# Optimization experiments

Measured on AMD Instinct MI355X. Metric: run time of the kernel, lower is better.

The kernel has to match this reference:

```python
"""Hybrid bidirectional encoder block (1 layer), post-norm with DeepNorm residual scaling.

Inputs (see setup_inputs): x (BATCH, SEQ, D_MODEL) float32 plus per-layer parameters
stacked along a leading DEPTH axis. Output: (BATCH, SEQ, D_MODEL).

Per layer:
  z = x @ W_in  -> [pool input | lru input | lru gelu-gate | 2 merge-gate logits]
  branch A: multi-scale centred mean pooling (windows 2,4,8,16 over 4 channel groups,
            cumulative-sum form) minus identity, per-group linear map, per-channel scale
  branch B: centred width-4 depthwise conv -> bidirectional RG-LRU (separate gates/decay
            per direction, summed) -> * gelu(gate)
  m = sigmoid(gA) * (A @ W_pool_up) + sigmoid(gB) * (B @ W_lru_up);  mix = m @ W_out + b_out
  x = LN1(alpha * x + mix)
  x = LN2(alpha * x + squared-ReLU MLP(x))
"""
import jax, jax.numpy as jnp
from jax import lax

D_MODEL = 2048
BATCH = 2
SEQ = 4096
DEPTH = 1

POOL_WIDTH = D_MODEL
POOL_WINDOWS = (2, 4, 8, 16)
N_POOL_GROUPS = len(POOL_WINDOWS)
POOL_GROUP_WIDTH = POOL_WIDTH // N_POOL_GROUPS
LRU_WIDTH = D_MODEL
LRU_BLOCK = 256
N_LRU_HEADS = LRU_WIDTH // LRU_BLOCK
CONV_WIDTH = 4
LRU_C = 8.0
N_DIRS = 2
N_BRANCHES = 2
D_FF = 4 * D_MODEL
IN_WIDTH = POOL_WIDTH + 2 * LRU_WIDTH + N_BRANCHES * D_MODEL
DN_ALPHA = (2.0 * DEPTH) ** 0.25
DN_BETA = (8.0 * DEPTH) ** -0.25
LN_EPS = 1e-5


def layer_norm(x, g, b):
    xf = x.astype(jnp.float32)
    mu = jnp.mean(xf, axis=-1, keepdims=True)
    xc = xf - mu
    var = jnp.mean(xc * xc, axis=-1, keepdims=True)
    y = xc * lax.rsqrt(var + LN_EPS) * g.astype(jnp.float32) + b.astype(jnp.float32)
    return y.astype(x.dtype)


def multiscale_pool(u, pool_w, pool_scale):
    B, S, P = u.shape
    uf = u.astype(jnp.float32)
    csum = jnp.pad(jnp.cumsum(uf, axis=1), ((0, 0), (1, 0), (0, 0)))
    t = jnp.arange(S)
    outs = []
    for g, w in enumerate(POOL_WINDOWS):
        lo = jnp.clip(t - w // 2, 0, S)
        hi = jnp.clip(t + w // 2, 0, S)
        sl = slice(g * POOL_GROUP_WIDTH, (g + 1) * POOL_GROUP_WIDTH)
        c = csum[:, :, sl]
        mean = (c[:, hi] - c[:, lo]) / (hi - lo).astype(jnp.float32)[None, :, None]
        outs.append(mean - uf[:, :, sl])
    d = jnp.stack(outs, axis=2)
    y = jnp.einsum('bsgi,gio->bsgo', d, pool_w.astype(jnp.float32)).reshape(B, S, P)
    return (y * pool_scale.astype(jnp.float32)).astype(u.dtype)


def centred_depthwise_conv(u, w, b):
    S = u.shape[1]
    left = CONV_WIDTH // 2
    right = CONV_WIDTH - 1 - left
    up = jnp.pad(u, ((0, 0), (left, right), (0, 0)))
    y = b
    for k in range(CONV_WIDTH):
        y = y + up[:, k:k + S, :] * w[k]
    return y


def _lin_combine(p, q):
    a1, b1 = p
    a2, b2 = q
    return a1 * a2, a2 * b1 + b2


def rg_lru(xc, wa, ba, wx, bx, lam, reverse):
    B, S, R = xc.shape
    xf = xc.astype(jnp.float32)
    xh = xf.reshape(B, S, N_LRU_HEADS, LRU_BLOCK)
    r = jax.nn.sigmoid(jnp.einsum('bshi,hio->bsho', xh, wa.astype(jnp.float32)).reshape(B, S, R) + ba.astype(jnp.float32))
    i = jax.nn.sigmoid(jnp.einsum('bshi,hio->bsho', xh, wx.astype(jnp.float32)).reshape(B, S, R) + bx.astype(jnp.float32))
    log_a = -LRU_C * jax.nn.softplus(-lam.astype(jnp.float32)) * r
    a = jnp.exp(log_a)
    inp = jnp.sqrt(-jnp.expm1(2.0 * log_a)) * (i * xf)
    _, h = lax.associative_scan(_lin_combine, (a, inp), axis=1, reverse=reverse)
    return h


def hybrid_mixer(x, w_in, pool_w, pool_scale, conv_w, conv_b, lru_wa, lru_ba, lru_wx, lru_bx,
                 lru_lambda, w_pool_up, w_lru_up, w_out, b_out):
    B, S, D = x.shape
    z = jnp.einsum('bsd,de->bse', x, w_in)
    o1 = POOL_WIDTH
    o2 = o1 + LRU_WIDTH
    o3 = o2 + LRU_WIDTH
    u_pool, u_lru, u_gate, g_logits = z[..., :o1], z[..., o1:o2], z[..., o2:o3], z[..., o3:]
    y_pool = multiscale_pool(u_pool, pool_w, pool_scale)
    xc = centred_depthwise_conv(u_lru, conv_w, conv_b)
    h = (rg_lru(xc, lru_wa[0], lru_ba[0], lru_wx[0], lru_bx[0], lru_lambda[0], False)
         + rg_lru(xc, lru_wa[1], lru_ba[1], lru_wx[1], lru_bx[1], lru_lambda[1], True))
    y_lru = h.astype(x.dtype) * jax.nn.gelu(u_gate)
    g = jax.nn.sigmoid(g_logits.astype(jnp.float32)).astype(x.dtype).reshape(B, S, N_BRANCHES, D)
    m = (g[:, :, 0] * jnp.einsum('bsp,pd->bsd', y_pool, w_pool_up)
         + g[:, :, 1] * jnp.einsum('bsr,rd->bsd', y_lru, w_lru_up))
    return jnp.einsum('bsd,de->bse', m, w_out) + b_out


def sq_relu_mlp(x, w1, b1, w2, b2):
    hdn = jnp.square(jax.nn.relu(jnp.einsum('bsd,df->bsf', x, w1) + b1))
    return jnp.einsum('bsf,fd->bsd', hdn, w2) + b2


def setup_inputs(seed: int = 0) -> dict:
    key = jax.random.key(seed)
    ks = jax.random.split(key, 24)
    f32 = jnp.float32
    L, D, P, R = DEPTH, D_MODEL, POOL_WIDTH, LRU_WIDTH
    nrm = lambda k, shape, s: jax.random.normal(k, shape, f32) * s
    a_base = jax.random.uniform(ks[10], (L, N_DIRS, R), f32, minval=0.9, maxval=0.999)
    s = a_base ** (1.0 / LRU_C)
    lam = jnp.log(s) - jnp.log1p(-s)
    return {
        "x": nrm(ks[0], (BATCH, SEQ, D), 1.0),
        "w_in": nrm(ks[1], (L, D, IN_WIDTH), D ** -0.5),
        "pool_w": nrm(ks[2], (L, N_POOL_GROUPS, POOL_GROUP_WIDTH, POOL_GROUP_WIDTH), POOL_GROUP_WIDTH ** -0.5),
        "pool_scale": 1.0 + nrm(ks[3], (L, P), 0.1),
        "conv_w": nrm(ks[4], (L, CONV_WIDTH, R), CONV_WIDTH ** -0.5),
        "conv_b": nrm(ks[5], (L, R), 0.01),
        "lru_wa": nrm(ks[6], (L, N_DIRS, N_LRU_HEADS, LRU_BLOCK, LRU_BLOCK), LRU_BLOCK ** -0.5),
        "lru_ba": nrm(ks[7], (L, N_DIRS, R), 0.01),
        "lru_wx": nrm(ks[8], (L, N_DIRS, N_LRU_HEADS, LRU_BLOCK, LRU_BLOCK), LRU_BLOCK ** -0.5),
        "lru_bx": nrm(ks[9], (L, N_DIRS, R), 0.01),
        "lru_lambda": lam,
        "w_pool_up": nrm(ks[11], (L, P, D), DN_BETA * P ** -0.5),
        "w_lru_up": nrm(ks[12], (L, R, D), DN_BETA * R ** -0.5),
        "w_out": nrm(ks[13], (L, D, D), DN_BETA * D ** -0.5),
        "b_out": nrm(ks[14], (L, D), 0.01),
        "ln1_g": 1.0 + nrm(ks[15], (L, D), 0.1),
        "ln1_b": nrm(ks[16], (L, D), 0.01),
        "w_ff1": nrm(ks[17], (L, D, D_FF), D ** -0.5),
        "b_ff1": nrm(ks[18], (L, D_FF), 0.01),
        "w_ff2": nrm(ks[19], (L, D_FF, D), DN_BETA * D_FF ** -0.5),
        "b_ff2": nrm(ks[20], (L, D), 0.01),
        "ln2_g": 1.0 + nrm(ks[21], (L, D), 0.1),
        "ln2_b": nrm(ks[22], (L, D), 0.01),
    }


def reference(x, w_in, pool_w, pool_scale, conv_w, conv_b, lru_wa, lru_ba, lru_wx, lru_bx,
              lru_lambda, w_pool_up, w_lru_up, w_out, b_out, ln1_g, ln1_b,
              w_ff1, b_ff1, w_ff2, b_ff2, ln2_g, ln2_b):
    for l in range(DEPTH):
        mix = hybrid_mixer(x, w_in[l], pool_w[l], pool_scale[l], conv_w[l], conv_b[l],
                           lru_wa[l], lru_ba[l], lru_wx[l], lru_bx[l], lru_lambda[l],
                           w_pool_up[l], w_lru_up[l], w_out[l], b_out[l])
        x = layer_norm(DN_ALPHA * x + mix, ln1_g[l], ln1_b[l])
        ff = sq_relu_mlp(x, w_ff1[l], b_ff1[l], w_ff2[l], b_ff2[l])
        x = layer_norm(DN_ALPHA * x + ff, ln2_g[l], ln2_b[l])
    return x
```

## Files before the change

### kernel.hip

```cpp
#include <hip/hip_runtime.h>
#include <hip/hip_cooperative_groups.h>
#include <cstdio>
#include <cstdint>
namespace cg = cooperative_groups;

#ifndef MK_N_LAUNCHES
#define MK_N_LAUNCHES 1
#endif

namespace pg8 {
#define PG8_LAS __attribute__((address_space(3)))
typedef unsigned short bf16_t;
typedef short bf16x8 __attribute__((ext_vector_type(8)));
typedef float f32x4 __attribute__((ext_vector_type(4)));
typedef float f32x2 __attribute__((ext_vector_type(2)));
typedef unsigned u32x4 __attribute__((ext_vector_type(4)));
typedef unsigned u32x2 __attribute__((ext_vector_type(2)));
constexpr int BM = 256, BK = 64, HALF = 128, HTB = HALF * BK * 2, STAGE_BYTES = 8 * HTB, NXCD = 8, WGM = 8;

__host__ __device__ __forceinline__ int lds_byte(int r, int c) { const int st = (r >> 4) * 2 + (c >> 5), rr = r & 15, cc = c & 31, ob = rr * 64 + cc * 2; return st * 1024 + (ob ^ (((ob >> 9) & 1) << 5)); }
__host__ __device__ __forceinline__ void stage_rc(int b, int& R, int& C) { const int st = b / 1024, sb = b % 1024, swz = sb ^ (((sb >> 9) & 1) << 5); R = (st >> 1) * 16 + swz / 64; C = (st & 1) * 32 + (swz % 64) / 2; }
__host__ __device__ __forceinline__ int perm32(int rho) { const int n = rho >> 4, i = rho & 15; return 8 * (i >> 2) + 4 * n + (i & 3); }

struct Unit { int pm, pn; };
struct Gemm { const bf16_t* A; const bf16_t* Bt; int lda, ldb, nt, adiv, astride; };

struct StaticOrder {
    int nM, nN, nwg, G, c;
    __device__ void init(int nM_, int nN_, int G_, int c_) { nM = nM_; nN = nN_; nwg = nM * nN; G = G_; c = c_; }
    __device__ bool next(int i, Unit& u) const {
        const long L = (long)i * G + c; if (L >= nwg) return false;
        int wgid = (int)L; { const int q = nwg / NXCD, r = nwg % NXCD, xcd = wgid % NXCD, off = wgid / NXCD; wgid = (xcd < r ? xcd * (q + 1) : r * (q + 1) + (xcd - r) * q) + off; }
        const int nig = WGM * nN, gid = wgid / nig, fm = gid * WGM, gsz = (nM - fm) < WGM ? (nM - fm) : WGM;
        u.pm = fm + ((wgid % nig) % gsz); u.pn = (wgid % nig) / gsz; return true;
    }
};

__device__ __forceinline__ unsigned cvt_pk_bf16(float lo, float hi) { unsigned r; asm volatile("v_cvt_pk_bf16_f32 %0, %1, %2" : "=v"(r) : "v"(lo), "v"(hi)); return r; }
__device__ __forceinline__ float bf_lo(unsigned w) { return __builtin_bit_cast(float, w << 16); }
__device__ __forceinline__ float bf_hi(unsigned w) { return __builtin_bit_cast(float, w & 0xffff0000u); }
__device__ __forceinline__ float fsigmoid(float v) { return __builtin_amdgcn_rcpf(1.0f + __builtin_amdgcn_exp2f(-1.44269504f * v)); }
__device__ __forceinline__ float gelu_tanh(float v) { const float y = v * (1.0f + 0.044715f * v * v); return v * __builtin_amdgcn_rcpf(1.0f + __builtin_amdgcn_exp2f(-2.30220819f * y)); }
template <int CTRL> __device__ __forceinline__ float dpp(float old, float src) {
    return __builtin_bit_cast(float, __builtin_amdgcn_update_dpp(__builtin_bit_cast(int, old), __builtin_bit_cast(int, src), CTRL, 0xf, 0xf, false));
}
#define EPI_BAR() do { asm volatile("s_waitcnt lgkmcnt(0)" ::: "memory"); __builtin_amdgcn_s_barrier(); asm volatile("" ::: "memory"); } while (0)

typedef f32x4 Acc[2][2][4][2];
constexpr int MT = 8192, DM = 2048;

struct EpiZ {
    static constexpr bool PERM = true, MID = false;
    bf16_t* Z0;
    __device__ __forceinline__ void operator()(Acc& acc, const Unit& u, int wr, int wc, int fr, int fq, PG8_LAS unsigned char*) const {
        const int region = u.pn >> 3;
        bf16_t* base = Z0 + (size_t)region * ((size_t)MT * DM) + (size_t)(u.pm * BM + wr * 64 + fr) * DM + (u.pn & 7) * BM + wc * 32 + 8 * fq;
#pragma unroll
        for (int ai = 0; ai < 2; ++ai)
#pragma unroll
            for (int m = 0; m < 4; ++m) { bf16_t* rowp = base + (size_t)(ai * HALF + m * 16) * DM;
#pragma unroll
                for (int bj = 0; bj < 2; ++bj) { f32x4 v0 = acc[ai][bj][m][0], v1 = acc[ai][bj][m][1];
                    if (region == 2) {
#pragma unroll
                        for (int e = 0; e < 4; ++e) { v0[e] = gelu_tanh(v0[e]); v1[e] = gelu_tanh(v1[e]); }
                    } else if (region >= 3) {
#pragma unroll
                        for (int e = 0; e < 4; ++e) { v0[e] = fsigmoid(v0[e]); v1[e] = fsigmoid(v1[e]); }
                    }
                    u32x4 w; w.x = cvt_pk_bf16(v0[0], v0[1]); w.y = cvt_pk_bf16(v0[2], v0[3]); w.z = cvt_pk_bf16(v1[0], v1[1]); w.w = cvt_pk_bf16(v1[2], v1[3]);
                    *(u32x4*)(rowp + bj * HALF) = w; } }
    }
};
template <int MODE> struct EpiB {
    static constexpr bool PERM = true, MID = false;
    bf16_t* O; int ldc; const float* vec;
    __device__ __forceinline__ void operator()(Acc& acc, const Unit& u, int wr, int wc, int fr, int fq, PG8_LAS unsigned char*) const {
        const int col0 = u.pn * BM + wc * 32 + 8 * fq;
        f32x4 bv[2][2];
#pragma unroll
        for (int bj = 0; bj < 2; ++bj)
#pragma unroll
            for (int n = 0; n < 2; ++n) bv[bj][n] = *(const f32x4*)(vec + col0 + bj * HALF + 4 * n);
        bf16_t* base = O + (size_t)(u.pm * BM + wr * 64 + fr) * ldc + col0;
#pragma unroll
        for (int ai = 0; ai < 2; ++ai)
#pragma unroll
            for (int m = 0; m < 4; ++m) { bf16_t* rowp = base + (size_t)(ai * HALF + m * 16) * ldc;
#pragma unroll
                for (int bj = 0; bj < 2; ++bj) { f32x4 v0, v1;
                    if (MODE == 0) { v0 = acc[ai][bj][m][0] * bv[bj][0]; v1 = acc[ai][bj][m][1] * bv[bj][1]; }
                    else { v0 = acc[ai][bj][m][0] + bv[bj][0]; v1 = acc[ai][bj][m][1] + bv[bj][1];
#pragma unroll
                        for (int e = 0; e < 4; ++e) { const float a = fmaxf(v0[e], 0.f), b = fmaxf(v1[e], 0.f); v0[e] = a * a; v1[e] = b * b; } }
                    u32x4 w; w.x = cvt_pk_bf16(v0[0], v0[1]); w.y = cvt_pk_bf16(v0[2], v0[3]); w.z = cvt_pk_bf16(v1[0], v1[1]); w.w = cvt_pk_bf16(v1[2], v1[3]);
                    *(u32x4*)(rowp + bj * HALF) = w; } }
    }
};
struct EpiMerge {
    static constexpr bool PERM = true, MID = true;
    const bf16_t* GA; const bf16_t* GB; bf16_t* O;
    __device__ __forceinline__ void mid(Acc& acc, const Unit& u, int wr, int wc, int fr, int fq) const {
        const size_t off0 = (size_t)(u.pm * BM + wr * 64 + fr) * DM + u.pn * BM + wc * 32 + 8 * fq;
#pragma unroll
        for (int ai = 0; ai < 2; ++ai)
#pragma unroll
            for (int m = 0; m < 4; ++m) {
#pragma unroll
                for (int bj = 0; bj < 2; ++bj) { const size_t off = off0 + (size_t)(ai * HALF + m * 16) * DM + bj * HALF;
                    const u32x4 a = *(const u32x4*)(GA + off), b = *(const u32x4*)(GB + off);
                    f32x4 r0, r1;
                    r0[0] = bf_lo(a.x) * __builtin_amdgcn_rcpf(bf_lo(b.x)); r0[1] = bf_hi(a.x) * __builtin_amdgcn_rcpf(bf_hi(b.x));
                    r0[2] = bf_lo(a.y) * __builtin_amdgcn_rcpf(bf_lo(b.y)); r0[3] = bf_hi(a.y) * __builtin_amdgcn_rcpf(bf_hi(b.y));
                    r1[0] = bf_lo(a.z) * __builtin_amdgcn_rcpf(bf_lo(b.z)); r1[1] = bf_hi(a.z) * __builtin_amdgcn_rcpf(bf_hi(b.z));
                    r1[2] = bf_lo(a.w) * __builtin_amdgcn_rcpf(bf_lo(b.w)); r1[3] = bf_hi(a.w) * __builtin_amdgcn_rcpf(bf_hi(b.w));
                    acc[ai][bj][m][0] *= r0; acc[ai][bj][m][1] *= r1; }
                asm volatile("" ::: "memory"); }
    }
    __device__ __forceinline__ void operator()(Acc& acc, const Unit& u, int wr, int wc, int fr, int fq, PG8_LAS unsigned char*) const {
        const size_t off0 = (size_t)(u.pm * BM + wr * 64 + fr) * DM + u.pn * BM + wc * 32 + 8 * fq;
#pragma unroll
        for (int ai = 0; ai < 2; ++ai)
#pragma unroll
            for (int m = 0; m < 4; ++m) {
#pragma unroll
                for (int bj = 0; bj < 2; ++bj) { const size_t off = off0 + (size_t)(ai * HALF + m * 16) * DM + bj * HALF;
                    const u32x4 b = *(const u32x4*)(GB + off);
                    const f32x4 v0 = acc[ai][bj][m][0], v1 = acc[ai][bj][m][1];
                    u32x4 w; w.x = cvt_pk_bf16(v0[0] * bf_lo(b.x), v0[1] * bf_hi(b.x)); w.y = cvt_pk_bf16(v0[2] * bf_lo(b.y), v0[3] * bf_hi(b.y));
                    w.z = cvt_pk_bf16(v1[0] * bf_lo(b.z), v1[1] * bf_hi(b.z)); w.w = cvt_pk_bf16(v1[2] * bf_lo(b.w), v1[3] * bf_hi(b.w));
                    *(u32x4*)(O + off) = w; }
                asm volatile("" ::: "memory"); }
    }
};
struct EpiRes {
    static constexpr bool PERM = false, MID = false;
    const float* base; float* out; const float* bias; float alpha;
    __device__ __forceinline__ void operator()(Acc& acc, const Unit& u, int wr, int wc, int fr, int fq, PG8_LAS unsigned char*) const {
        const int col0 = u.pn * BM + wc * 32 + 4 * fq;
        f32x4 bv[2][2];
#pragma unroll
        for (int bj = 0; bj < 2; ++bj)
#pragma unroll
            for (int n = 0; n < 2; ++n) bv[bj][n] = *(const f32x4*)(bias + col0 + bj * HALF + n * 16);
        const size_t off0 = (size_t)(u.pm * BM + wr * 64 + fr) * DM + col0;
#pragma unroll
        for (int ai = 0; ai < 2; ++ai)
#pragma unroll
            for (int m = 0; m < 4; ++m) { const size_t off = off0 + (size_t)(ai * HALF + m * 16) * DM;
#pragma unroll
                for (int bj = 0; bj < 2; ++bj)
#pragma unroll
                    for (int n = 0; n < 2; ++n) { const f32x4 bs = *(const f32x4*)(base + off + bj * HALF + n * 16);
                        *(f32x4*)(out + off + bj * HALF + n * 16) = bs * alpha + acc[ai][bj][m][n] + bv[bj][n]; }
                asm volatile("" ::: "memory"); }
    }
};
#define GATE_SCAN(SHIFT, a, b) do { float ap_, bp_; \
    ap_ = dpp<SHIFT + 1>(1.0f, a); bp_ = dpp<SHIFT + 1>(0.0f, b); b = a * bp_ + b; a = a * ap_; \
    ap_ = dpp<SHIFT + 2>(1.0f, a); bp_ = dpp<SHIFT + 2>(0.0f, b); b = a * bp_ + b; a = a * ap_; \
    ap_ = dpp<SHIFT + 4>(1.0f, a); bp_ = dpp<SHIFT + 4>(0.0f, b); b = a * bp_ + b; a = a * ap_; \
    ap_ = dpp<SHIFT + 8>(1.0f, a); bp_ = dpp<SHIFT + 8>(0.0f, b); b = a * bp_ + b; a = a * ap_; } while (0)
template <int PASS> struct EpiGate {
    static constexpr bool PERM = false, MID = false;
    const bf16_t* XC; const bf16_t* GG; bf16_t* YY; const float* BA; const float* BX; const float* KC; f32x2* AGG;
    __device__ __forceinline__ void operator()(Acc& acc, const Unit& u, int wr, int wc, int fr, int fq, PG8_LAS unsigned char* ldsx) const {
        const int tid = (wr * 4 + wc) * 64 + fq * 16 + fr;
        const int chb = u.pn * 64, cl = wc * 16 + fq * 4, ch0 = chb + cl;
        PG8_LAS float* GS = (PG8_LAS float*)ldsx;
        if (PASS == 2) {
            const int s = tid >> 7, d = (tid >> 6) & 1, c = tid & 63;
            const int sg = u.pm * 4 + s, b0 = sg & ~63;
            const f32x2* ag = AGG + (size_t)d * DM + chb + c;
            float cy = 0.f;
            if (d == 0) { for (int p = b0; p < sg; ++p) { const f32x2 ah = ag[(size_t)p * (2 * DM)]; cy = ah.x * cy + ah.y; } }
            else { for (int p = b0 + 63; p > sg; --p) { const f32x2 ah = ag[(size_t)p * (2 * DM)]; cy = ah.x * cy + ah.y; } }
            GS[tid] = cy;
            EPI_BAR();
        }
        const unsigned rbase = (unsigned)((u.pm * BM + wr * 64 + fr) * DM + ch0);
#define GATE_ELEM(ai, d) do { \
            int cho_ = (d) * DM + ch0; asm volatile("" : "+v"(cho_)); \
            const f32x4 ba_ = *(const f32x4*)(BA + cho_), bx_ = *(const f32x4*)(BX + cho_), kc_ = *(const f32x4*)(KC + cho_); \
            _Pragma("unroll") for (int m = 0; m < 4; ++m) { \
                unsigned xoff = rbase + (unsigned)(((ai) * HALF + m * 16) * DM); asm volatile("" : "+v"(xoff)); \
                const u32x2 xw = *(const u32x2*)(XC + xoff); \
                f32x4 xv; xv[0] = bf_lo(xw.x); xv[1] = bf_hi(xw.x); xv[2] = bf_lo(xw.y); xv[3] = bf_hi(xw.y); \
                _Pragma("unroll") for (int e = 0; e < 4; ++e) { \
                    const float r = fsigmoid(acc[ai][d][m][0][e] + ba_[e]); \
                    const float ig = fsigmoid(acc[ai][d][m][1][e] + bx_[e]); \
                    const float a = __builtin_amdgcn_exp2f(kc_[e] * r); \
                    const float sq = __builtin_amdgcn_sqrtf(fmaxf(1.0f - a * a, 0.f)); \
                    acc[ai][d][m][0][e] = a; acc[ai][d][m][1][e] = sq * (ig * xv[e]); } \
                asm volatile("" ::: "memory"); __builtin_amdgcn_sched_barrier(0); } } while (0)
#pragma unroll
        for (int ai = 0; ai < 2; ++ai) {
            const int s = 2 * ai + wr;
            f32x4 cf = (f32x4){0.f, 0.f, 0.f, 0.f}, cb = cf, Af = (f32x4){1.f, 1.f, 1.f, 1.f}, Ab = Af;
            GATE_ELEM(ai, 0);
            if (PASS == 2) cf = *(const PG8_LAS f32x4*)(GS + (s * 2 + 0) * 64 + cl);
#pragma unroll
            for (int m = 0; m < 4; ++m) {
#pragma unroll
                for (int e = 0; e < 4; ++e) {
                    float a = acc[ai][0][m][0][e], b = acc[ai][0][m][1][e];
                    GATE_SCAN(0x110, a, b);
                    const float h = a * cf[e] + b;
                    acc[ai][0][m][1][e] = h; cf[e] = dpp<0x15F>(0.f, h);
                    if (PASS == 1) Af[e] *= dpp<0x15F>(0.f, a);
                }
                __builtin_amdgcn_sched_barrier(0);
            }
            GATE_ELEM(ai, 1);
            if (PASS == 2) cb = *(const PG8_LAS f32x4*)(GS + (s * 2 + 1) * 64 + cl);
#pragma unroll
            for (int m = 3; m >= 0; --m) {
                f32x4 hb;
#pragma unroll
                for (int e = 0; e < 4; ++e) {
                    float a = acc[ai][1][m][0][e], b = acc[ai][1][m][1][e];
                    GATE_SCAN(0x100, a, b);
                    const float h = a * cb[e] + b;
                    hb[e] = h; cb[e] = dpp<0x150>(0.f, h);
                    if (PASS == 1) Ab[e] *= dpp<0x150>(0.f, a);
                }
                if (PASS == 2) {
                    unsigned goff = rbase + (unsigned)((ai * HALF + m * 16) * DM); asm volatile("" : "+v"(goff));
                    const unsigned yoff = 2u * goff - (unsigned)ch0 + (unsigned)DM;
                    const u32x2 gw = *(const u32x2*)(GG + goff);
                    f32x4 gv; gv[0] = bf_lo(gw.x); gv[1] = bf_hi(gw.x); gv[2] = bf_lo(gw.y); gv[3] = bf_hi(gw.y);
                    const f32x4 y = (acc[ai][0][m][1] + hb) * gv;
                    u32x2 w; w.x = cvt_pk_bf16(y[0], y[1]); w.y = cvt_pk_bf16(y[2], y[3]);
                    *(u32x2*)(YY + yoff) = w;
                }
                asm volatile("" ::: "memory"); __builtin_amdgcn_sched_barrier(0);
            }
            if (PASS == 1) {
                f32x2* ag = AGG + (size_t)(u.pm * 4 + s) * (2 * DM) + ch0;
                if (fr == 15) { *(f32x4*)(ag) = (f32x4){Af[0], cf[0], Af[1], cf[1]}; *(f32x4*)(ag + 2) = (f32x4){Af[2], cf[2], Af[3], cf[3]}; }
                if (fr == 0) { *(f32x4*)(ag + DM) = (f32x4){Ab[0], cb[0], Ab[1], cb[1]}; *(f32x4*)(ag + DM + 2) = (f32x4){Ab[2], cb[2], Ab[3], cb[3]}; }
            }
        }
    }
};

template <class Epi>
__device__ __forceinline__ void gemm_phase(PG8_LAS unsigned char* lds, const Gemm g, const StaticOrder& S, const Epi& E) {
    const int tid = threadIdx.x, wid = __builtin_amdgcn_readfirstlane(tid >> 6), lane = tid & 63, wr = wid >> 2, wc = wid & 3, fr = lane & 15, fq = lane >> 4;
    const int nt = g.nt;
    unsigned voffA[2], voffB[2];
#pragma unroll
    for (int i = 0; i < 2; ++i) { int R, C; stage_rc(tid * 16 + i * 8192, R, C); const int Rb = Epi::PERM ? ((R & ~31) + perm32(R & 31)) : R;
        voffA[i] = (unsigned)(R * g.lda + C) * 2u; voffB[i] = (unsigned)(Rb * g.ldb + C) * 2u; }
    const size_t kstep = (size_t)(BK * 2);
    const size_t hstepA = (size_t)HALF * g.lda * 2, hstepB = (size_t)HALF * g.ldb * 2;
    const unsigned ldsw = (unsigned)wid * 1024u;
    const int aoff = lds_byte(wr * 64 + fr, fq * 8), boff = lds_byte(wc * 32 + fr, fq * 8);
    PG8_LAS unsigned char* ldsx = lds + STAGE_BYTES;
#define PG8_UA(u) ((const char*)g.A + ((size_t)(u).pm * BM * g.lda + (size_t)((u).pn / g.adiv) * g.astride) * 2)
#define PG8_UB(u) ((const char*)g.Bt + (size_t)(u).pn * BM * g.ldb * 2)
#define PG8_SA(b, h) (((b) * 2 + (h)) * HTB)
#define PG8_SB(b, h) ((4 + (b) * 2 + (h)) * HTB)
#define PG8_STAGE(bufoff, gbase, voff) do { _Pragma("unroll") for (int _i = 0; _i < 2; ++_i) \
        __builtin_amdgcn_global_load_lds((const unsigned*)((const char*)(gbase) + (voff)[_i]), (PG8_LAS unsigned*)(lds + (bufoff) + ldsw + _i * 8192), 16, 0, 0); } while (0)
#define PG8_LDA(dst, b, h) do { _Pragma("unroll") for (int m = 0; m < 4; ++m) _Pragma("unroll") for (int k = 0; k < 2; ++k) dst[m][k] = *(const PG8_LAS bf16x8*)(lds + PG8_SA(b, h) + aoff + m * 2048 + k * 1024); } while (0)
#define PG8_LDB(dst, b, h) do { _Pragma("unroll") for (int n = 0; n < 2; ++n) _Pragma("unroll") for (int k = 0; k < 2; ++k) dst[n][k] = *(const PG8_LAS bf16x8*)(lds + PG8_SB(b, h) + boff + n * 2048 + k * 1024); } while (0)
#define PG8_MMA(ai, bj, At, Bt) do { __builtin_amdgcn_s_setprio(1); _Pragma("unroll") for (int m = 0; m < 4; ++m) _Pragma("unroll") for (int n = 0; n < 2; ++n) _Pragma("unroll") for (int k = 0; k < 2; ++k) \
        acc[ai][bj][m][n] = __builtin_amdgcn_mfma_f32_16x16x32_bf16(Bt[n][k], At[m][k], acc[ai][bj][m][n], 0, 0, 0); __builtin_amdgcn_s_setprio(0); } while (0)
#define PG8_WAIT_V(n) asm volatile("s_waitcnt vmcnt(" #n ")" ::: "memory")
#define PG8_WAIT_L(n) asm volatile("s_waitcnt lgkmcnt(" #n ")" ::: "memory")
#define PG8_BAR __builtin_amdgcn_s_barrier()
#define PG8_SCHED __builtin_amdgcn_sched_barrier(0)
    Unit cur, nxt; int ui = 0;
    if (!S.next(0, cur)) return;
    Acc acc;
#pragma unroll
    for (int a = 0; a < 2; ++a)
#pragma unroll
        for (int b = 0; b < 2; ++b)
#pragma unroll
            for (int m = 0; m < 4; ++m)
#pragma unroll
                for (int n = 0; n < 2; ++n) acc[a][b][m][n] = (f32x4){0.f, 0.f, 0.f, 0.f};
    bf16x8 At[4][2], B0[2][2], B1[2][2];
    const char* cA = PG8_UA(cur); const char* cB = PG8_UB(cur);
    PG8_STAGE(PG8_SB(0, 0), cB, voffB); PG8_STAGE(PG8_SB(0, 1), cB + hstepB, voffB); PG8_STAGE(PG8_SA(0, 0), cA, voffA); PG8_STAGE(PG8_SA(0, 1), cA + hstepA, voffA);
    if (wr == 1) PG8_BAR;
    PG8_WAIT_V(2); PG8_BAR;
    PG8_STAGE(PG8_SB(1, 0), cB + kstep, voffB); PG8_STAGE(PG8_SA(1, 0), cA + kstep, voffA); PG8_STAGE(PG8_SB(1, 1), cB + hstepB + kstep, voffB);
    PG8_WAIT_V(6); PG8_BAR;
    for (;;) {
        const bool has_next = S.next(ui + 1, nxt);
        const char* nA = has_next ? PG8_UA(nxt) : cA; const char* nB = has_next ? PG8_UB(nxt) : cB;
        for (int t = 0; t < nt; t += 2) {
            if constexpr (Epi::MID) { if (t == (nt >> 1)) { int fr_ = fr, fq_ = fq; asm volatile("" : "+v"(fr_), "+v"(fq_)); E.mid(acc, cur, wr, wc, fr_, fq_); } }
            const bool last = (t == nt - 2);
            const char* a1 = cA + (size_t)(t + 1) * kstep;
            const char* a2 = last ? nA : cA + (size_t)(t + 2) * kstep; const char* b2 = last ? nB : cB + (size_t)(t + 2) * kstep;
            const char* a3 = a2 + kstep; const char* b3 = b2 + kstep;
            PG8_LDB(B0, 0, 0); PG8_LDB(B1, 0, 1); PG8_SCHED; PG8_LDA(At, 0, 0); PG8_STAGE(PG8_SA(1, 1), a1 + hstepA, voffA);
            PG8_WAIT_V(8); PG8_WAIT_L(0); PG8_BAR; PG8_MMA(0, 0, At, B0); PG8_MMA(0, 1, At, B1); PG8_BAR; PG8_SCHED;
            PG8_LDA(At, 0, 1); PG8_STAGE(PG8_SB(0, 0), b2, voffB); PG8_STAGE(PG8_SB(0, 1), b2 + hstepB, voffB); PG8_STAGE(PG8_SA(0, 0), a2, voffA);
            PG8_WAIT_V(8); PG8_WAIT_L(0); PG8_BAR; PG8_MMA(1, 0, At, B0); PG8_MMA(1, 1, At, B1); PG8_BAR; PG8_SCHED;
            PG8_LDB(B0, 1, 0); PG8_LDB(B1, 1, 1); PG8_SCHED; PG8_LDA(At, 1, 0); PG8_STAGE(PG8_SA(0, 1), a2 + hstepA, voffA);
            PG8_WAIT_V(8); PG8_WAIT_L(0); PG8_BAR; PG8_MMA(0, 0, At, B0); PG8_MMA(0, 1, At, B1); PG8_BAR; PG8_SCHED;
            PG8_LDA(At, 1, 1); PG8_STAGE(PG8_SB(1, 0), b3, voffB); PG8_STAGE(PG8_SB(1, 1), b3 + hstepB, voffB); PG8_STAGE(PG8_SA(1, 0), a3, voffA);
            PG8_WAIT_V(8); PG8_WAIT_L(0); PG8_BAR; PG8_MMA(1, 0, At, B0); PG8_MMA(1, 1, At, B1); PG8_BAR; PG8_SCHED;
        }
        if (wr == 0) PG8_BAR;
        asm volatile("" ::: "memory"); __builtin_amdgcn_sched_barrier(0);
        { int fr_ = fr, fq_ = fq; asm volatile("" : "+v"(fr_), "+v"(fq_)); E(acc, cur, wr, wc, fr_, fq_, ldsx); }
        if (!has_next) break;
#pragma unroll
        for (int a = 0; a < 2; ++a)
#pragma unroll
            for (int b = 0; b < 2; ++b)
#pragma unroll
                for (int m = 0; m < 4; ++m)
#pragma unroll
                    for (int n = 0; n < 2; ++n) acc[a][b][m][n] = (f32x4){0.f, 0.f, 0.f, 0.f};
        cur = nxt; cA = nA; cB = nB; ++ui;
        if (wr == 1) PG8_BAR;
    }
    PG8_WAIT_V(0);
    PG8_BAR;
#undef PG8_UA
#undef PG8_UB
#undef PG8_SA
#undef PG8_SB
#undef PG8_STAGE
#undef PG8_LDA
#undef PG8_LDB
#undef PG8_MMA
#undef PG8_WAIT_V
#undef PG8_WAIT_L
#undef PG8_BAR
#undef PG8_SCHED
}
}

using pg8::bf16_t; using pg8::f32x4; using pg8::f32x2; using pg8::u32x4; using pg8::u32x2;
#define LAS __attribute__((address_space(3)))
constexpr int MT = 8192, DM = 2048, SEQ = 4096, NIN = 10240, FF = 8192;
constexpr float DN_ALPHA = 1.189207115002721f, LN_EPS = 1e-5f;
constexpr size_t MiB = 1u << 20;
constexpr size_t WS_BAR = 65536, WS_BAR_BYTES = 16384;
constexpr size_t WS_KC = 0, WS_AGG = 296 * MiB;
constexpr size_t WS_WIN = 2 * MiB, WS_XB = 42 * MiB, WS_POOLT = 74 * MiB, WS_WG = 76 * MiB, WS_WUP = 80 * MiB, WS_WOUT = 96 * MiB;
constexpr size_t WS_Z = 104 * MiB;
constexpr size_t WS_UP = WS_Z, WS_UL = WS_Z + 32 * MiB, WS_GG = WS_Z + 64 * MiB, WS_GA = WS_Z + 96 * MiB, WS_GB = WS_Z + 128 * MiB;
constexpr size_t WS_D = 264 * MiB, WS_XC = 34 * MiB, WS_W1 = 2 * MiB;
constexpr size_t WS_YY = 104 * MiB, WS_MB = 264 * MiB, WS_V1 = 168 * MiB;
constexpr size_t WS_X1 = 232 * MiB, WS_X1B = 34 * MiB, WS_W2 = 66 * MiB, WS_H = 104 * MiB, WS_V2 = 2 * MiB;
constexpr size_t WS_END = 320 * MiB;
constexpr int LDS_BYTES = 147456, LDS_MISC = 131072 + 12288;
constexpr int NPHASE = 11;


#define XB_TMO      128
#define XB_XCNT(j)  (256  + 64 * (j))
#define XB_XSUB(j)  (1280 + 64 * (j))
#define XB_XGEN(j)  (2304 + 64 * (j))
#define XB_TOP      3328
#define XB_TOPGEN   3392
#define XCD_BAR_WORDS 3456
#define XB_SPIN_CAP (1u << 18)
__device__ __forceinline__ unsigned xb_ld(unsigned* p)              { return __hip_atomic_load(p, __ATOMIC_RELAXED, __HIP_MEMORY_SCOPE_AGENT); }
__device__ __forceinline__ unsigned xb_add(unsigned* p, unsigned v) { return __hip_atomic_fetch_add(p, v, __ATOMIC_RELAXED, __HIP_MEMORY_SCOPE_AGENT); }
__device__ __forceinline__ unsigned xb_xcc_id() { return (unsigned)__builtin_amdgcn_s_getreg((3 << 11) | 20) & 0xFu; }
#define XB_SPIN(cond, bar) do { unsigned _sp = 0; while (cond) { __builtin_amdgcn_s_sleep(1); \
    if ((++_sp & 255u) == 0u) { if (xb_ld(&(bar)[XB_TMO])) break; if (_sp > XB_SPIN_CAP) { atomicAdd(&(bar)[XB_TMO], 1u); break; } } } } while (0)
struct XcdBarrier { unsigned* bar; unsigned x; volatile LAS unsigned* st; };
__device__ __forceinline__ XcdBarrier xcd_barrier_post(unsigned* bar, volatile LAS unsigned* st) {
    XcdBarrier b; b.bar = bar; b.x = xb_xcc_id(); b.st = st;
    if (threadIdx.x == 0) (void)xb_add(&bar[XB_XCNT(b.x)], 1u);
    return b;
}
__device__ __forceinline__ void xcd_barrier_complete(unsigned* bar, unsigned x, unsigned& nloc, unsigned& nx) {
    const unsigned G = gridDim.x * gridDim.y * gridDim.z;
    unsigned sum, cnt, mine, sp = 0u;
    for (;;) {
        sum = 0u; cnt = 0u; mine = 0u;
#pragma unroll
        for (unsigned j = 0; j < 16; ++j) { const unsigned c = xb_ld(&bar[XB_XCNT(j)]); sum += c; cnt += (c > 0u) ? 1u : 0u; mine = (j == x) ? c : mine; }
        if (sum == G) break;
        __builtin_amdgcn_s_sleep(1);
        if ((++sp & 255u) == 0u) { if (xb_ld(&bar[XB_TMO])) break; if (sp > XB_SPIN_CAP) { atomicAdd(&bar[XB_TMO], 1u); break; } }
    }
    nloc = mine > 0u ? mine : 1u; nx = cnt > 0u ? cnt : 1u;
}
__device__ __forceinline__ void xcd_barrier(const XcdBarrier& b) {
    asm volatile("s_waitcnt vmcnt(0)" ::: "memory");
    __syncthreads();
    if (threadIdx.x == 0) {
        unsigned* bar = b.bar;
        __builtin_amdgcn_s_waitcnt(0);
        unsigned nloc = b.st[0], nx = b.st[1];
        if (nloc == 0u) { xcd_barrier_complete(bar, b.x, nloc, nx); b.st[0] = nloc; b.st[1] = nx; }
        const unsigned old = xb_add(&bar[XB_XSUB(b.x)], 1u);
        const unsigned gen = old / nloc;
        if (old + 1u == (gen + 1u) * nloc) {
            __builtin_amdgcn_fence(__ATOMIC_RELEASE, "agent");
            asm volatile("s_waitcnt vmcnt(0)" ::: "memory");
            const unsigned og = xb_add(&bar[XB_TOP], 1u);
            const unsigned tg = og / nx;
            if (og + 1u == (tg + 1u) * nx) xb_add(&bar[XB_TOPGEN], 1u);
            else XB_SPIN(xb_ld(&bar[XB_TOPGEN]) == tg, bar);
            __builtin_amdgcn_fence(__ATOMIC_ACQUIRE, "agent");
            xb_add(&bar[XB_XGEN(b.x)], 1u);
            asm volatile("s_waitcnt vmcnt(0)" ::: "memory");
        } else {
            XB_SPIN(xb_ld(&bar[XB_XGEN(b.x)]) == gen, bar);
            __builtin_amdgcn_fence(__ATOMIC_ACQUIRE, "agent");
            asm volatile("s_waitcnt vmcnt(0)" ::: "memory");
        }
    }
    __syncthreads();
}

__device__ __forceinline__ float wave_sum(float v) {
#pragma unroll
    for (int o = 1; o < 64; o <<= 1) v += __shfl_xor(v, o);
    return v;
}
__device__ __forceinline__ void transpose_item(const float* S, int lds_, bf16_t* Dst, int ldd, int k0, int n0, int mode, int dgoff, LAS float* scr, int lane) {
    {
        const int kr = lane >> 4, nc = (lane & 15) * 4;
        const float* sp = S + (size_t)(k0 + kr) * lds_ + n0 + nc;
#pragma unroll
        for (int i = 0; i < 16; ++i) { const f32x4 v = *(const f32x4*)(sp + (size_t)(4 * i) * lds_); LAS float* d = scr + (4 * i + kr) * 65 + nc; d[0] = v[0]; d[1] = v[1]; d[2] = v[2]; d[3] = v[3]; }
    }
    asm volatile("s_waitcnt lgkmcnt(0)" ::: "memory");
#pragma unroll
    for (int j = 0; j < 8; ++j) {
        const int q = j * 64 + lane, n = q >> 3, c = q & 7;
        const LAS float* s = scr + (8 * c) * 65 + n;
        u32x4 o; o.x = pg8::cvt_pk_bf16(s[0], s[65]); o.y = pg8::cvt_pk_bf16(s[130], s[195]); o.z = pg8::cvt_pk_bf16(s[260], s[325]); o.w = pg8::cvt_pk_bf16(s[390], s[455]);
        const int nn = n0 + n;
        const int row = mode == 0 ? nn : ((nn >> 6) * 256 + dgoff + ((nn & 63) >> 4) * 32 + (nn & 15));
        *(u32x4*)(Dst + (size_t)row * ldd + k0 + 8 * c) = o;
    }
    asm volatile("s_waitcnt lgkmcnt(0)" ::: "memory");
}
__device__ __forceinline__ void transpose_matrix(const float* S, int K, int N, bf16_t* Dst, int ldd, int it, LAS float* scr, int lane) {
    const int nblk = N >> 6, kb = it / nblk, nb = it % nblk;
    transpose_item(S, N, Dst, ldd, kb * 64, nb * 64, 0, 0, scr, lane);
}

struct Args {
    const float *x, *w_in, *pool_w, *pool_scale, *conv_w, *conv_b, *lru_wa, *lru_ba, *lru_wx, *lru_bx, *lru_lambda, *w_pool_up, *w_lru_up, *w_out, *b_out,
        *ln1_g, *ln1_b, *w_ff1, *b_ff1, *w_ff2, *b_ff2, *ln2_g, *ln2_b;
    float* out; unsigned char* ws; int ph_lo, ph_hi;
};

__device__ __forceinline__ void ln_rows(const float* V, const float* g, const float* b, float* outf, bf16_t* outb, int gw, int NGW, int lane) {
    for (int row = gw; row < MT; row += NGW) {
        const f32x4* vr = (const f32x4*)(V + (size_t)row * DM) + lane;
        f32x4 v[8]; float s = 0.f;
#pragma unroll
        for (int j = 0; j < 8; ++j) { v[j] = vr[64 * j]; s += (v[j][0] + v[j][1]) + (v[j][2] + v[j][3]); }
        const float mean = wave_sum(s) * (1.f / DM); float s2 = 0.f;
#pragma unroll
        for (int j = 0; j < 8; ++j) { v[j] = v[j] - mean; s2 += (v[j][0] * v[j][0] + v[j][1] * v[j][1]) + (v[j][2] * v[j][2] + v[j][3] * v[j][3]); }
        const float rstd = 1.0f / sqrtf(wave_sum(s2) * (1.f / DM) + LN_EPS);
#pragma unroll
        for (int j = 0; j < 8; ++j) {
            const f32x4 gg = *((const f32x4*)g + lane + 64 * j), bb = *((const f32x4*)b + lane + 64 * j);
            const f32x4 y = v[j] * rstd * gg + bb;
            *((f32x4*)(outf + (size_t)row * DM) + lane + 64 * j) = y;
            if (outb) { u32x2 w; w.x = pg8::cvt_pk_bf16(y[0], y[1]); w.y = pg8::cvt_pk_bf16(y[2], y[3]); *((u32x2*)(outb + (size_t)row * DM) + lane + 64 * j) = w; }
        }
    }
}

__global__ void __launch_bounds__(512, 2) fwd_kernel(Args a) {
    extern __shared__ __attribute__((aligned(16))) unsigned char lds_raw[];
    LAS unsigned char* lds = (LAS unsigned char*)lds_raw;
    const int G = gridDim.x, bx = blockIdx.x;
#define THREAD_IDS() int tid = threadIdx.x; asm volatile("" : "+v"(tid)); const int lane = tid & 63, wave = __builtin_amdgcn_readfirstlane(tid >> 6); \
    const int gw = bx * 8 + wave, NGW = G * 8, gt = bx * 512 + tid, NT = G * 512; LAS float* scr = (LAS float*)(lds + wave * 16640); (void)lane; (void)gw; (void)NGW; (void)gt; (void)NT; (void)scr
    unsigned char* ws = a.ws;
    bf16_t* WinT = (bf16_t*)(ws + WS_WIN); bf16_t* XB = (bf16_t*)(ws + WS_XB); bf16_t* PoolT = (bf16_t*)(ws + WS_POOLT); bf16_t* WgT = (bf16_t*)(ws + WS_WG);
    bf16_t* WupT = (bf16_t*)(ws + WS_WUP); bf16_t* WoutT = (bf16_t*)(ws + WS_WOUT); bf16_t* W1T = (bf16_t*)(ws + WS_W1); bf16_t* W2T = (bf16_t*)(ws + WS_W2);
    bf16_t* Z0 = (bf16_t*)(ws + WS_Z); bf16_t* UP = (bf16_t*)(ws + WS_UP); bf16_t* UL = (bf16_t*)(ws + WS_UL); bf16_t* GGb = (bf16_t*)(ws + WS_GG);
    bf16_t* GAb = (bf16_t*)(ws + WS_GA); bf16_t* GBb = (bf16_t*)(ws + WS_GB);
    bf16_t* Db = (bf16_t*)(ws + WS_D); bf16_t* XCb = (bf16_t*)(ws + WS_XC); bf16_t* YY = (bf16_t*)(ws + WS_YY); bf16_t* Mb = (bf16_t*)(ws + WS_MB);
    float* V1 = (float*)(ws + WS_V1); float* X1 = (float*)(ws + WS_X1); bf16_t* X1B = (bf16_t*)(ws + WS_X1B); bf16_t* Hb = (bf16_t*)(ws + WS_H); float* V2 = (float*)(ws + WS_V2);
    float* KC = (float*)(ws + WS_KC); f32x2* AGG = (f32x2*)(ws + WS_AGG);
    const int lo = a.ph_lo, hi = a.ph_hi;
    if (lo < 0) cg::this_grid().sync();
    volatile LAS unsigned* misc = (volatile LAS unsigned*)(lds + LDS_MISC);
    if (threadIdx.x < 2) misc[threadIdx.x] = 0u;
    __syncthreads();
    const XcdBarrier gbar = xcd_barrier_post((unsigned*)(ws + WS_BAR), misc);
#ifndef PH_MASK
#define PH_MASK 0x7ff
#endif
#define IN(k) (((PH_MASK >> (k)) & 1) && lo <= (k) && (k) < hi)
#define SEAM(k) do { if (IN(k) && IN((k) + 1)) xcd_barrier(gbar); } while (0)

    if (IN(0)) {
        THREAD_IDS();
        constexpr int I_IN = 32 * 160, I_POOL = 4 * 64, I_G = 32 * 16, I_UP = 1024, I_OUT = 1024;
        constexpr int NITEMS = I_IN + I_POOL + I_G + 2 * I_UP + I_OUT;
        for (int it = gw; it < NITEMS; it += NGW) {
            int r = it;
            if (r < I_IN) { transpose_matrix(a.w_in, DM, NIN, WinT, DM, r, scr, lane); continue; } r -= I_IN;
            if (r < I_POOL) { const int g = r >> 6; transpose_matrix(a.pool_w + (size_t)g * 512 * 512, 512, 512, PoolT + (size_t)g * 512 * 512, 512, r & 63, scr, lane); continue; } r -= I_POOL;
            if (r < I_G) { const int mat = r >> 4, sub = r & 15, h = mat & 7, gate = (mat >> 3) & 1, dir = mat >> 4;
                const float* S = (gate ? a.lru_wx : a.lru_wa) + (size_t)(dir * 8 + h) * 256 * 256;
                transpose_item(S, 256, WgT + (size_t)h * 4 * 256 * 256, 256, (sub >> 2) * 64, (sub & 3) * 64, 1, 128 * dir + 16 * gate, scr, lane); continue; } r -= I_G;
            if (r < I_UP) { transpose_matrix(a.w_pool_up, DM, DM, WupT, 2 * DM, r, scr, lane); continue; } r -= I_UP;
            if (r < I_UP) { transpose_matrix(a.w_lru_up, DM, DM, WupT + DM, 2 * DM, r, scr, lane); continue; } r -= I_UP;
            transpose_matrix(a.w_out, DM, DM, WoutT, DM, r, scr, lane);
        }
        for (int i = gt; i < MT * DM / 8; i += NT) {
            const f32x4 v0 = *((const f32x4*)a.x + 2 * (size_t)i), v1 = *((const f32x4*)a.x + 2 * (size_t)i + 1);
            u32x4 w; w.x = pg8::cvt_pk_bf16(v0[0], v0[1]); w.y = pg8::cvt_pk_bf16(v0[2], v0[3]); w.z = pg8::cvt_pk_bf16(v1[0], v1[1]); w.w = pg8::cvt_pk_bf16(v1[2], v1[3]);
            *((u32x4*)XB + i) = w;
        }
        if (gt < 2 * DM) KC[gt] = -8.0f * 1.44269504f * log1pf(expf(-a.lru_lambda[gt]));
    }
    SEAM(0);
    if (IN(1)) {
        pg8::Gemm g{XB, WinT, DM, DM, DM / 64, 1, 0}; pg8::StaticOrder S; S.init(32, NIN / 256, G, bx);
        pg8::EpiZ E{Z0};
        pg8::gemm_phase<pg8::EpiZ>(lds, g, S, E);
    }
    SEAM(1);
    if (IN(2)) {
        THREAD_IDS();
        for (int item = gt; item < 512 * 512; item += NT) {
            const int chunk = item & 511, run = item >> 9;
            const int row0 = run * 16, t0 = row0 & (SEQ - 1), rowb = row0 - t0;
            if (chunk < 256) {
                const int c0 = chunk * 8, h = 1 << (chunk >> 6);
                const bf16_t* U = UP + (size_t)rowb * DM + c0;
                float sum[8];
#pragma unroll
                for (int e = 0; e < 8; ++e) sum[e] = 0.f;
                for (int s = t0 - h; s < t0 + h; ++s) if (s >= 0 && s < SEQ) { const u32x4 w = *(const u32x4*)(U + (size_t)s * DM);
                    sum[0] += pg8::bf_lo(w.x); sum[1] += pg8::bf_hi(w.x); sum[2] += pg8::bf_lo(w.y); sum[3] += pg8::bf_hi(w.y); sum[4] += pg8::bf_lo(w.z); sum[5] += pg8::bf_hi(w.z); sum[6] += pg8::bf_lo(w.w); sum[7] += pg8::bf_hi(w.w); }
                for (int i = 0; i < 16; ++i) {
                    const int t = t0 + i; const int lo_ = t - h < 0 ? 0 : t - h, hi_ = t + h > SEQ ? SEQ : t + h;
                    const float inv = 1.0f / (float)(hi_ - lo_);
                    const u32x4 w = *(const u32x4*)(U + (size_t)t * DM);
                    u32x4 o;
                    o.x = pg8::cvt_pk_bf16(sum[0] * inv - pg8::bf_lo(w.x), sum[1] * inv - pg8::bf_hi(w.x)); o.y = pg8::cvt_pk_bf16(sum[2] * inv - pg8::bf_lo(w.y), sum[3] * inv - pg8::bf_hi(w.y));
                    o.z = pg8::cvt_pk_bf16(sum[4] * inv - pg8::bf_lo(w.z), sum[5] * inv - pg8::bf_hi(w.z)); o.w = pg8::cvt_pk_bf16(sum[6] * inv - pg8::bf_lo(w.w), sum[7] * inv - pg8::bf_hi(w.w));
                    *(u32x4*)(Db + (size_t)(rowb + t) * DM + c0) = o;
                    if (t + h < SEQ) { const u32x4 q = *(const u32x4*)(U + (size_t)(t + h) * DM);
                        sum[0] += pg8::bf_lo(q.x); sum[1] += pg8::bf_hi(q.x); sum[2] += pg8::bf_lo(q.y); sum[3] += pg8::bf_hi(q.y); sum[4] += pg8::bf_lo(q.z); sum[5] += pg8::bf_hi(q.z); sum[6] += pg8::bf_lo(q.w); sum[7] += pg8::bf_hi(q.w); }
                    if (t - h >= 0) { const u32x4 q = *(const u32x4*)(U + (size_t)(t - h) * DM);
                        sum[0] -= pg8::bf_lo(q.x); sum[1] -= pg8::bf_hi(q.x); sum[2] -= pg8::bf_lo(q.y); sum[3] -= pg8::bf_hi(q.y); sum[4] -= pg8::bf_lo(q.z); sum[5] -= pg8::bf_hi(q.z); sum[6] -= pg8::bf_lo(q.w); sum[7] -= pg8::bf_hi(q.w); }
                }
            } else {
                const int c0 = (chunk - 256) * 8;
                const bf16_t* U = UL + (size_t)rowb * DM + c0;
                f32x4 w0[4], w1[4];
#pragma unroll
                for (int k = 0; k < 4; ++k) { w0[k] = *(const f32x4*)(a.conv_w + k * DM + c0); w1[k] = *(const f32x4*)(a.conv_w + k * DM + c0 + 4); }
                const f32x4 b0 = *(const f32x4*)(a.conv_b + c0), b1 = *(const f32x4*)(a.conv_b + c0 + 4);
                const u32x4 zz = (u32x4){0u, 0u, 0u, 0u};
                u32x4 r0 = (t0 - 2 >= 0) ? *(const u32x4*)(U + (size_t)(t0 - 2) * DM) : zz;
                u32x4 r1 = (t0 - 1 >= 0) ? *(const u32x4*)(U + (size_t)(t0 - 1) * DM) : zz;
                u32x4 r2 = *(const u32x4*)(U + (size_t)t0 * DM);
                for (int i = 0; i < 16; ++i) {
                    const int t = t0 + i;
                    const u32x4 r3 = (t + 1 < SEQ) ? *(const u32x4*)(U + (size_t)(t + 1) * DM) : zz;
                    f32x4 y0 = b0, y1 = b1;
#define CONV_TAP(rk, k) do { y0 += (f32x4){pg8::bf_lo(rk.x), pg8::bf_hi(rk.x), pg8::bf_lo(rk.y), pg8::bf_hi(rk.y)} * w0[k]; y1 += (f32x4){pg8::bf_lo(rk.z), pg8::bf_hi(rk.z), pg8::bf_lo(rk.w), pg8::bf_hi(rk.w)} * w1[k]; } while (0)
                    CONV_TAP(r0, 0); CONV_TAP(r1, 1); CONV_TAP(r2, 2); CONV_TAP(r3, 3);
#undef CONV_TAP
                    u32x4 o; o.x = pg8::cvt_pk_bf16(y0[0], y0[1]); o.y = pg8::cvt_pk_bf16(y0[2], y0[3]); o.z = pg8::cvt_pk_bf16(y1[0], y1[1]); o.w = pg8::cvt_pk_bf16(y1[2], y1[3]);
                    *(u32x4*)(XCb + (size_t)(rowb + t) * DM + c0) = o;
                    r0 = r1; r1 = r2; r2 = r3;
                }
            }
        }
        for (int it = gw; it < 32 * 128; it += NGW) transpose_matrix(a.w_ff1, DM, FF, W1T, DM, it, scr, lane);
    }
    SEAM(2);
    if (IN(3)) {
        { pg8::Gemm g{Db, PoolT, DM, 512, 8, 2, 512}; pg8::StaticOrder S; S.init(32, 8, G, bx);
          pg8::EpiB<0> E{YY, 2 * DM, a.pool_scale};
          pg8::gemm_phase<pg8::EpiB<0>>(lds, g, S, E); }
        { pg8::Gemm g{XCb, WgT, DM, 256, 4, 4, 256}; pg8::StaticOrder S; S.init(32, 32, G, bx);
          pg8::EpiGate<1> E{XCb, GGb, YY, a.lru_ba, a.lru_bx, KC, AGG};
          pg8::gemm_phase<pg8::EpiGate<1>>(lds, g, S, E); }
    }
    SEAM(3);
    if (IN(4)) {
        pg8::Gemm g{XCb, WgT, DM, 256, 4, 4, 256}; pg8::StaticOrder S; S.init(32, 32, G, bx);
        pg8::EpiGate<2> E{XCb, GGb, YY, a.lru_ba, a.lru_bx, KC, AGG};
        pg8::gemm_phase<pg8::EpiGate<2>>(lds, g, S, E);
    }
    SEAM(4);
    if (IN(5)) {
        pg8::Gemm g{YY, WupT, 2 * DM, 2 * DM, 2 * DM / 64, 1, 0}; pg8::StaticOrder S; S.init(32, 8, G, bx);
        pg8::EpiMerge E{GAb, GBb, Mb};
        pg8::gemm_phase<pg8::EpiMerge>(lds, g, S, E);
    }
    SEAM(5);
    if (IN(6)) {
        pg8::Gemm g{Mb, WoutT, DM, DM, DM / 64, 1, 0}; pg8::StaticOrder S; S.init(32, 8, G, bx);
        pg8::EpiRes E{a.x, V1, a.b_out, DN_ALPHA};
        pg8::gemm_phase<pg8::EpiRes>(lds, g, S, E);
    }
    SEAM(6);
    if (IN(7)) {
        THREAD_IDS();
        ln_rows(V1, a.ln1_g, a.ln1_b, X1, X1B, gw, NGW, lane);
        for (int it = gw; it < 128 * 32; it += NGW) transpose_matrix(a.w_ff2, FF, DM, W2T, FF, it, scr, lane);
    }
    SEAM(7);
    if (IN(8)) {
        pg8::Gemm g{X1B, W1T, DM, DM, DM / 64, 1, 0}; pg8::StaticOrder S; S.init(32, FF / 256, G, bx);
        pg8::EpiB<1> E{Hb, FF, a.b_ff1};
        pg8::gemm_phase<pg8::EpiB<1>>(lds, g, S, E);
    }
    SEAM(8);
    if (IN(9)) {
        pg8::Gemm g{Hb, W2T, FF, FF, FF / 64, 1, 0}; pg8::StaticOrder S; S.init(32, 8, G, bx);
        pg8::EpiRes E{X1, V2, a.b_ff2, DN_ALPHA};
        pg8::gemm_phase<pg8::EpiRes>(lds, g, S, E);
    }
    SEAM(9);
    if (IN(10)) { THREAD_IDS(); ln_rows(V2, a.ln2_g, a.ln2_b, a.out, nullptr, gw, NGW, lane); }
#undef IN
#undef SEAM
}

extern "C" void kernel_launch(void* const* d_in, const int* in_sizes, int n_in, void* d_out, int out_size, void* d_ws, size_t ws_size, hipStream_t stream) {
    static int grid = 0;
    if (grid == 0) {
        if (n_in != 23 || in_sizes[0] != MT * DM || out_size != MT * DM || ws_size < WS_END) { fprintf(stderr, "kernel_launch: unexpected shapes (n_in %d, ws %zu)\n", n_in, ws_size); grid = -1; return; }
        int dev = 0, cus = 0, per_cu = 0;
        hipGetDevice(&dev); hipDeviceGetAttribute(&cus, hipDeviceAttributeMultiprocessorCount, dev);
        if (hipFuncSetAttribute((const void*)fwd_kernel, hipFuncAttributeMaxDynamicSharedMemorySize, LDS_BYTES) != hipSuccess) { fprintf(stderr, "kernel_launch: hipFuncSetAttribute failed\n"); grid = -1; return; }
        hipOccupancyMaxActiveBlocksPerMultiprocessor(&per_cu, (const void*)fwd_kernel, 512, LDS_BYTES);
        (void)hipGetLastError();
        if (per_cu < 1) per_cu = 1;
        grid = cus * per_cu;
        if (grid > 256) grid = 256;
    }
    if (grid < 0) return;
    if (hipMemsetAsync((char*)d_ws + WS_BAR, 0, WS_BAR_BYTES, stream) != hipSuccess) { fprintf(stderr, "kernel_launch: memset failed\n"); return; }
    Args a{};
    const float** ap = (const float**)&a;
    for (int i = 0; i < 23; ++i) ap[i] = (const float*)d_in[i];
    a.out = (float*)d_out; a.ws = (unsigned char*)d_ws;
#if MK_N_LAUNCHES == 1
    a.ph_lo = 0; a.ph_hi = NPHASE;
    void* args[] = {&a};
    hipError_t e = hipLaunchCooperativeKernel((const void*)fwd_kernel, dim3(grid), dim3(512), args, LDS_BYTES, stream);
    if (e != hipSuccess) fprintf(stderr, "cooperative launch failed: %s (grid %d)\n", hipGetErrorString(e), grid);
#else
    for (int p = 0; p < NPHASE; ++p) { a.ph_lo = p; a.ph_hi = p + 1; hipLaunchKernelGGL(fwd_kernel, dim3(grid), dim3(512), LDS_BYTES, stream, a); }
#endif
}
```

Before: 1.369 ms.

## Restructure LRU gate scan, batch loads in pool/conv, read kernargs directly

Several changes land together. The LRU gate epilogue gets a permuted A-row mapping so each lane owns 4 consecutive timesteps; it does a local serial scan across them before the cross-lane DPP scan, which cuts the DPP scan steps per element. It also prefetches the XC and GG loads up front and unrolls the carry-in aggregate loads into batches of 16. The pooling and conv loops batch their global loads four rows at a time, the K loop gets nounroll, memory fences are relaxed, kernel args are read through the kernarg pointer, and an optional probe relaunch is added. Together these aim to cut scan latency and load stalls, at the cost of extra register pressure and new index-permutation logic that must stay exact.

```diff
diff --git a/kernel.hip b/kernel.hip
--- a/kernel.hip
+++ b/kernel.hip
@@ -50,7 +50,7 @@
 constexpr int MT = 8192, DM = 2048;
 
 struct EpiZ {
-    static constexpr bool PERM = true, MID = false;
+    static constexpr bool PERM = true, MID = false, APERM = false;
     bf16_t* Z0;
     __device__ __forceinline__ void operator()(Acc& acc, const Unit& u, int wr, int wc, int fr, int fq, PG8_LAS unsigned char*) const {
         const int region = u.pn >> 3;
@@ -73,7 +73,7 @@
     }
 };
 template <int MODE> struct EpiB {
-    static constexpr bool PERM = true, MID = false;
+    static constexpr bool PERM = true, MID = false, APERM = false;
     bf16_t* O; int ldc; const float* vec;
     __device__ __forceinline__ void operator()(Acc& acc, const Unit& u, int wr, int wc, int fr, int fq, PG8_LAS unsigned char*) const {
         const int col0 = u.pn * BM + wc * 32 + 8 * fq;
@@ -98,7 +98,7 @@
     }
 };
 struct EpiMerge {
-    static constexpr bool PERM = true, MID = true;
+    static constexpr bool PERM = true, MID = true, APERM = false;
     const bf16_t* GA; const bf16_t* GB; bf16_t* O;
     __device__ __forceinline__ void mid(Acc& acc, const Unit& u, int wr, int wc, int fr, int fq) const {
         const size_t off0 = (size_t)(u.pm * BM + wr * 64 + fr) * DM + u.pn * BM + wc * 32 + 8 * fq;
@@ -115,7 +115,7 @@
                     r1[0] = bf_lo(a.z) * __builtin_amdgcn_rcpf(bf_lo(b.z)); r1[1] = bf_hi(a.z) * __builtin_amdgcn_rcpf(bf_hi(b.z));
                     r1[2] = bf_lo(a.w) * __builtin_amdgcn_rcpf(bf_lo(b.w)); r1[3] = bf_hi(a.w) * __builtin_amdgcn_rcpf(bf_hi(b.w));
                     acc[ai][bj][m][0] *= r0; acc[ai][bj][m][1] *= r1; }
-                asm volatile("" ::: "memory"); }
+                if (m & 1) asm volatile("" ::: "memory"); }
     }
     __device__ __forceinline__ void operator()(Acc& acc, const Unit& u, int wr, int wc, int fr, int fq, PG8_LAS unsigned char*) const {
         const size_t off0 = (size_t)(u.pm * BM + wr * 64 + fr) * DM + u.pn * BM + wc * 32 + 8 * fq;
@@ -130,11 +130,11 @@
                     u32x4 w; w.x = cvt_pk_bf16(v0[0] * bf_lo(b.x), v0[1] * bf_hi(b.x)); w.y = cvt_pk_bf16(v0[2] * bf_lo(b.y), v0[3] * bf_hi(b.y));
                     w.z = cvt_pk_bf16(v1[0] * bf_lo(b.z), v1[1] * bf_hi(b.z)); w.w = cvt_pk_bf16(v1[2] * bf_lo(b.w), v1[3] * bf_hi(b.w));
                     *(u32x4*)(O + off) = w; }
-                asm volatile("" ::: "memory"); }
+                if (m & 1) asm volatile("" ::: "memory"); }
     }
 };
 struct EpiRes {
-    static constexpr bool PERM = false, MID = false;
+    static constexpr bool PERM = false, MID = false, APERM = false;
     const float* base; float* out; const float* bias; float alpha;
     __device__ __forceinline__ void operator()(Acc& acc, const Unit& u, int wr, int wc, int fr, int fq, PG8_LAS unsigned char*) const {
         const int col0 = u.pn * BM + wc * 32 + 4 * fq;
@@ -162,7 +162,7 @@
     ap_ = dpp<SHIFT + 4>(1.0f, a); bp_ = dpp<SHIFT + 4>(0.0f, b); b = a * bp_ + b; a = a * ap_; \
     ap_ = dpp<SHIFT + 8>(1.0f, a); bp_ = dpp<SHIFT + 8>(0.0f, b); b = a * bp_ + b; a = a * ap_; } while (0)
 template <int PASS> struct EpiGate {
-    static constexpr bool PERM = false, MID = false;
+    static constexpr bool PERM = false, MID = false, APERM = true;
     const bf16_t* XC; const bf16_t* GG; bf16_t* YY; const float* BA; const float* BX; const float* KC; f32x2* AGG;
     __device__ __forceinline__ void operator()(Acc& acc, const Unit& u, int wr, int wc, int fr, int fq, PG8_LAS unsigned char* ldsx) const {
         const int tid = (wr * 4 + wc) * 64 + fq * 16 + fr;
@@ -173,63 +173,78 @@
             const int sg = u.pm * 4 + s, b0 = sg & ~63;
             const f32x2* ag = AGG + (size_t)d * DM + chb + c;
             float cy = 0.f;
-            if (d == 0) { for (int p = b0; p < sg; ++p) { const f32x2 ah = ag[(size_t)p * (2 * DM)]; cy = ah.x * cy + ah.y; } }
-            else { for (int p = b0 + 63; p > sg; --p) { const f32x2 ah = ag[(size_t)p * (2 * DM)]; cy = ah.x * cy + ah.y; } }
+            const int n = d == 0 ? sg - b0 : b0 + 63 - sg, p0 = d == 0 ? b0 : b0 + 63, st = d == 0 ? 1 : -1;
+            for (int i0 = 0; i0 < n; i0 += 16) {
+                f32x2 v[16];
+#pragma unroll
+                for (int j = 0; j < 16; ++j) { const int i = i0 + j < n ? i0 + j : n - 1; v[j] = ag[(size_t)(p0 + st * i) * (2 * DM)]; }
+#pragma unroll
+                for (int j = 0; j < 16; ++j) { if (i0 + j < n) cy = v[j].x * cy + v[j].y; }
+            }
             GS[tid] = cy;
             EPI_BAR();
         }
-        const unsigned rbase = (unsigned)((u.pm * BM + wr * 64 + fr) * DM + ch0);
+        const unsigned rbase = (unsigned)((u.pm * BM + wr * 64 + 4 * fr) * DM + ch0);
 #define GATE_ELEM(ai, d) do { \
             int cho_ = (d) * DM + ch0; asm volatile("" : "+v"(cho_)); \
             const f32x4 ba_ = *(const f32x4*)(BA + cho_), bx_ = *(const f32x4*)(BX + cho_), kc_ = *(const f32x4*)(KC + cho_); \
             _Pragma("unroll") for (int m = 0; m < 4; ++m) { \
-                unsigned xoff = rbase + (unsigned)(((ai) * HALF + m * 16) * DM); asm volatile("" : "+v"(xoff)); \
-                const u32x2 xw = *(const u32x2*)(XC + xoff); \
-                f32x4 xv; xv[0] = bf_lo(xw.x); xv[1] = bf_hi(xw.x); xv[2] = bf_lo(xw.y); xv[3] = bf_hi(xw.y); \
+                f32x4 xv; xv[0] = bf_lo(xw[m].x); xv[1] = bf_hi(xw[m].x); xv[2] = bf_lo(xw[m].y); xv[3] = bf_hi(xw[m].y); \
                 _Pragma("unroll") for (int e = 0; e < 4; ++e) { \
                     const float r = fsigmoid(acc[ai][d][m][0][e] + ba_[e]); \
                     const float ig = fsigmoid(acc[ai][d][m][1][e] + bx_[e]); \
                     const float a = __builtin_amdgcn_exp2f(kc_[e] * r); \
                     const float sq = __builtin_amdgcn_sqrtf(fmaxf(1.0f - a * a, 0.f)); \
                     acc[ai][d][m][0][e] = a; acc[ai][d][m][1][e] = sq * (ig * xv[e]); } \
-                asm volatile("" ::: "memory"); __builtin_amdgcn_sched_barrier(0); } } while (0)
+                __builtin_amdgcn_sched_barrier(0); } } while (0)
 #pragma unroll
         for (int ai = 0; ai < 2; ++ai) {
             const int s = 2 * ai + wr;
             f32x4 cf = (f32x4){0.f, 0.f, 0.f, 0.f}, cb = cf, Af = (f32x4){1.f, 1.f, 1.f, 1.f}, Ab = Af;
+            u32x2 xw[4], gw[4];
+#pragma unroll
+            for (int m = 0; m < 4; ++m) { unsigned xoff = rbase + (unsigned)((ai * HALF + m) * DM); asm volatile("" : "+v"(xoff)); xw[m] = *(const u32x2*)(XC + xoff); if (PASS == 2) gw[m] = *(const u32x2*)(GG + xoff); }
             GATE_ELEM(ai, 0);
             if (PASS == 2) cf = *(const PG8_LAS f32x4*)(GS + (s * 2 + 0) * 64 + cl);
 #pragma unroll
-            for (int m = 0; m < 4; ++m) {
-#pragma unroll
-                for (int e = 0; e < 4; ++e) {
-                    float a = acc[ai][0][m][0][e], b = acc[ai][0][m][1][e];
-                    GATE_SCAN(0x110, a, b);
-                    const float h = a * cf[e] + b;
-                    acc[ai][0][m][1][e] = h; cf[e] = dpp<0x15F>(0.f, h);
-                    if (PASS == 1) Af[e] *= dpp<0x15F>(0.f, a);
+            for (int e = 0; e < 4; ++e) {
+#pragma unroll
+                for (int m = 1; m < 4; ++m) { acc[ai][0][m][1][e] = acc[ai][0][m][0][e] * acc[ai][0][m - 1][1][e] + acc[ai][0][m][1][e]; acc[ai][0][m][0][e] *= acc[ai][0][m - 1][0][e]; }
+                float P = acc[ai][0][3][0][e], Q = acc[ai][0][3][1][e];
+                GATE_SCAN(0x110, P, Q);
+                const float st = P * cf[e] + Q;
+                if (PASS == 1) { Af[e] = dpp<0x15F>(0.f, P); cf[e] = dpp<0x15F>(0.f, st); }
+                else {
+                    const float cin = dpp<0x111>(cf[e], st);
+#pragma unroll
+                    for (int m = 0; m < 4; ++m) acc[ai][0][m][1][e] = acc[ai][0][m][0][e] * cin + acc[ai][0][m][1][e];
                 }
-                __builtin_amdgcn_sched_barrier(0);
             }
+            __builtin_amdgcn_sched_barrier(0);
             GATE_ELEM(ai, 1);
             if (PASS == 2) cb = *(const PG8_LAS f32x4*)(GS + (s * 2 + 1) * 64 + cl);
 #pragma unroll
-            for (int m = 3; m >= 0; --m) {
-                f32x4 hb;
-#pragma unroll
-                for (int e = 0; e < 4; ++e) {
-                    float a = acc[ai][1][m][0][e], b = acc[ai][1][m][1][e];
-                    GATE_SCAN(0x100, a, b);
-                    const float h = a * cb[e] + b;
-                    hb[e] = h; cb[e] = dpp<0x150>(0.f, h);
-                    if (PASS == 1) Ab[e] *= dpp<0x150>(0.f, a);
+            for (int e = 0; e < 4; ++e) {
+#pragma unroll
+                for (int m = 2; m >= 0; --m) { acc[ai][1][m][1][e] = acc[ai][1][m][0][e] * acc[ai][1][m + 1][1][e] + acc[ai][1][m][1][e]; acc[ai][1][m][0][e] *= acc[ai][1][m + 1][0][e]; }
+                float P = acc[ai][1][0][0][e], Q = acc[ai][1][0][1][e];
+                GATE_SCAN(0x100, P, Q);
+                const float st = P * cb[e] + Q;
+                if (PASS == 1) { Ab[e] = dpp<0x150>(0.f, P); cb[e] = dpp<0x150>(0.f, st); }
+                else {
+                    const float cin = dpp<0x101>(cb[e], st);
+#pragma unroll
+                    for (int m = 0; m < 4; ++m) acc[ai][1][m][1][e] = acc[ai][1][m][0][e] * cin + acc[ai][1][m][1][e];
                 }
-                if (PASS == 2) {
-                    unsigned goff = rbase + (unsigned)((ai * HALF + m * 16) * DM); asm volatile("" : "+v"(goff));
+            }
+            __builtin_amdgcn_sched_barrier(0);
+            if (PASS == 2) {
+#pragma unroll
+                for (int m = 0; m < 4; ++m) {
+                    unsigned goff = rbase + (unsigned)((ai * HALF + m) * DM); asm volatile("" : "+v"(goff));
                     const unsigned yoff = 2u * goff - (unsigned)ch0 + (unsigned)DM;
-                    const u32x2 gw = *(const u32x2*)(GG + goff);
-                    f32x4 gv; gv[0] = bf_lo(gw.x); gv[1] = bf_hi(gw.x); gv[2] = bf_lo(gw.y); gv[3] = bf_hi(gw.y);
-                    const f32x4 y = (acc[ai][0][m][1] + hb) * gv;
+                    f32x4 gv; gv[0] = bf_lo(gw[m].x); gv[1] = bf_hi(gw[m].x); gv[2] = bf_lo(gw[m].y); gv[3] = bf_hi(gw[m].y);
+                    const f32x4 y = (acc[ai][0][m][1] + acc[ai][1][m][1]) * gv;
                     u32x2 w; w.x = cvt_pk_bf16(y[0], y[1]); w.y = cvt_pk_bf16(y[2], y[3]);
                     *(u32x2*)(YY + yoff) = w;
                 }
@@ -251,7 +266,8 @@
     unsigned voffA[2], voffB[2];
 #pragma unroll
     for (int i = 0; i < 2; ++i) { int R, C; stage_rc(tid * 16 + i * 8192, R, C); const int Rb = Epi::PERM ? ((R & ~31) + perm32(R & 31)) : R;
-        voffA[i] = (unsigned)(R * g.lda + C) * 2u; voffB[i] = (unsigned)(Rb * g.ldb + C) * 2u; }
+        const int Ra = Epi::APERM ? ((R & 64) | ((R & 15) << 2) | ((R >> 4) & 3)) : R;
+        voffA[i] = (unsigned)(Ra * g.lda + C) * 2u; voffB[i] = (unsigned)(Rb * g.ldb + C) * 2u; }
     const size_t kstep = (size_t)(BK * 2);
     const size_t hstepA = (size_t)HALF * g.lda * 2, hstepB = (size_t)HALF * g.ldb * 2;
     const unsigned ldsw = (unsigned)wid * 1024u;
@@ -292,6 +308,7 @@
     for (;;) {
         const bool has_next = S.next(ui + 1, nxt);
         const char* nA = has_next ? PG8_UA(nxt) : cA; const char* nB = has_next ? PG8_UB(nxt) : cB;
+#pragma nounroll
         for (int t = 0; t < nt; t += 2) {
             if constexpr (Epi::MID) { if (t == (nt >> 1)) { int fr_ = fr, fq_ = fq; asm volatile("" : "+v"(fr_), "+v"(fq_)); E.mid(acc, cur, wr, wc, fr_, fq_); } }
             const bool last = (t == nt - 2);
@@ -479,7 +496,9 @@
     const int G = gridDim.x, bx = blockIdx.x;
 #define THREAD_IDS() int tid = threadIdx.x; asm volatile("" : "+v"(tid)); const int lane = tid & 63, wave = __builtin_amdgcn_readfirstlane(tid >> 6); \
     const int gw = bx * 8 + wave, NGW = G * 8, gt = bx * 512 + tid, NT = G * 512; LAS float* scr = (LAS float*)(lds + wave * 16640); (void)lane; (void)gw; (void)NGW; (void)gt; (void)NT; (void)scr
-    unsigned char* ws = a.ws;
+#define KARGS() const __attribute__((address_space(4))) Args* ka = (const __attribute__((address_space(4))) Args*)__builtin_amdgcn_kernarg_segment_ptr(); asm volatile("" : "+s"(ka))
+    int lo, hi; unsigned char* ws;
+    { KARGS(); lo = ka->ph_lo; hi = ka->ph_hi; ws = ka->ws; }
     bf16_t* WinT = (bf16_t*)(ws + WS_WIN); bf16_t* XB = (bf16_t*)(ws + WS_XB); bf16_t* PoolT = (bf16_t*)(ws + WS_POOLT); bf16_t* WgT = (bf16_t*)(ws + WS_WG);
     bf16_t* WupT = (bf16_t*)(ws + WS_WUP); bf16_t* WoutT = (bf16_t*)(ws + WS_WOUT); bf16_t* W1T = (bf16_t*)(ws + WS_W1); bf16_t* W2T = (bf16_t*)(ws + WS_W2);
     bf16_t* Z0 = (bf16_t*)(ws + WS_Z); bf16_t* UP = (bf16_t*)(ws + WS_UP); bf16_t* UL = (bf16_t*)(ws + WS_UL); bf16_t* GGb = (bf16_t*)(ws + WS_GG);
@@ -487,7 +506,6 @@
     bf16_t* Db = (bf16_t*)(ws + WS_D); bf16_t* XCb = (bf16_t*)(ws + WS_XC); bf16_t* YY = (bf16_t*)(ws + WS_YY); bf16_t* Mb = (bf16_t*)(ws + WS_MB);
     float* V1 = (float*)(ws + WS_V1); float* X1 = (float*)(ws + WS_X1); bf16_t* X1B = (bf16_t*)(ws + WS_X1B); bf16_t* Hb = (bf16_t*)(ws + WS_H); float* V2 = (float*)(ws + WS_V2);
     float* KC = (float*)(ws + WS_KC); f32x2* AGG = (f32x2*)(ws + WS_AGG);
-    const int lo = a.ph_lo, hi = a.ph_hi;
     if (lo < 0) cg::this_grid().sync();
     volatile LAS unsigned* misc = (volatile LAS unsigned*)(lds + LDS_MISC);
     if (threadIdx.x < 2) misc[threadIdx.x] = 0u;
@@ -499,36 +517,36 @@
 #define IN(k) (((PH_MASK >> (k)) & 1) && lo <= (k) && (k) < hi)
 #define SEAM(k) do { if (IN(k) && IN((k) + 1)) xcd_barrier(gbar); } while (0)
 
-    if (IN(0)) {
+    if (IN(0)) { KARGS();
         THREAD_IDS();
         constexpr int I_IN = 32 * 160, I_POOL = 4 * 64, I_G = 32 * 16, I_UP = 1024, I_OUT = 1024;
         constexpr int NITEMS = I_IN + I_POOL + I_G + 2 * I_UP + I_OUT;
         for (int it = gw; it < NITEMS; it += NGW) {
             int r = it;
-            if (r < I_IN) { transpose_matrix(a.w_in, DM, NIN, WinT, DM, r, scr, lane); continue; } r -= I_IN;
-            if (r < I_POOL) { const int g = r >> 6; transpose_matrix(a.pool_w + (size_t)g * 512 * 512, 512, 512, PoolT + (size_t)g * 512 * 512, 512, r & 63, scr, lane); continue; } r -= I_POOL;
+            if (r < I_IN) { transpose_matrix(ka->w_in, DM, NIN, WinT, DM, r, scr, lane); continue; } r -= I_IN;
+            if (r < I_POOL) { const int g = r >> 6; transpose_matrix(ka->pool_w + (size_t)g * 512 * 512, 512, 512, PoolT + (size_t)g * 512 * 512, 512, r & 63, scr, lane); continue; } r -= I_POOL;
             if (r < I_G) { const int mat = r >> 4, sub = r & 15, h = mat & 7, gate = (mat >> 3) & 1, dir = mat >> 4;
-                const float* S = (gate ? a.lru_wx : a.lru_wa) + (size_t)(dir * 8 + h) * 256 * 256;
+                const float* S = (gate ? ka->lru_wx : ka->lru_wa) + (size_t)(dir * 8 + h) * 256 * 256;
                 transpose_item(S, 256, WgT + (size_t)h * 4 * 256 * 256, 256, (sub >> 2) * 64, (sub & 3) * 64, 1, 128 * dir + 16 * gate, scr, lane); continue; } r -= I_G;
-            if (r < I_UP) { transpose_matrix(a.w_pool_up, DM, DM, WupT, 2 * DM, r, scr, lane); continue; } r -= I_UP;
-            if (r < I_UP) { transpose_matrix(a.w_lru_up, DM, DM, WupT + DM, 2 * DM, r, scr, lane); continue; } r -= I_UP;
-            transpose_matrix(a.w_out, DM, DM, WoutT, DM, r, scr, lane);
+            if (r < I_UP) { transpose_matrix(ka->w_pool_up, DM, DM, WupT, 2 * DM, r, scr, lane); continue; } r -= I_UP;
+            if (r < I_UP) { transpose_matrix(ka->w_lru_up, DM, DM, WupT + DM, 2 * DM, r, scr, lane); continue; } r -= I_UP;
+            transpose_matrix(ka->w_out, DM, DM, WoutT, DM, r, scr, lane);
         }
         for (int i = gt; i < MT * DM / 8; i += NT) {
-            const f32x4 v0 = *((const f32x4*)a.x + 2 * (size_t)i), v1 = *((const f32x4*)a.x + 2 * (size_t)i + 1);
+            const f32x4 v0 = *((const f32x4*)ka->x + 2 * (size_t)i), v1 = *((const f32x4*)ka->x + 2 * (size_t)i + 1);
             u32x4 w; w.x = pg8::cvt_pk_bf16(v0[0], v0[1]); w.y = pg8::cvt_pk_bf16(v0[2], v0[3]); w.z = pg8::cvt_pk_bf16(v1[0], v1[1]); w.w = pg8::cvt_pk_bf16(v1[2], v1[3]);
             *((u32x4*)XB + i) = w;
         }
-        if (gt < 2 * DM) KC[gt] = -8.0f * 1.44269504f * log1pf(expf(-a.lru_lambda[gt]));
+        if (gt < 2 * DM) KC[gt] = -8.0f * 1.44269504f * log1pf(expf(-ka->lru_lambda[gt]));
     }
     SEAM(0);
-    if (IN(1)) {
+    if (IN(1)) { KARGS();
         pg8::Gemm g{XB, WinT, DM, DM, DM / 64, 1, 0}; pg8::StaticOrder S; S.init(32, NIN / 256, G, bx);
         pg8::EpiZ E{Z0};
         pg8::gemm_phase<pg8::EpiZ>(lds, g, S, E);
     }
     SEAM(1);
-    if (IN(2)) {
+    if (IN(2)) { KARGS();
         THREAD_IDS();
         for (int item = gt; item < 512 * 512; item += NT) {
             const int chunk = item & 511, run = item >> 9;
@@ -541,92 +559,103 @@
                 for (int e = 0; e < 8; ++e) sum[e] = 0.f;
                 for (int s = t0 - h; s < t0 + h; ++s) if (s >= 0 && s < SEQ) { const u32x4 w = *(const u32x4*)(U + (size_t)s * DM);
                     sum[0] += pg8::bf_lo(w.x); sum[1] += pg8::bf_hi(w.x); sum[2] += pg8::bf_lo(w.y); sum[3] += pg8::bf_hi(w.y); sum[4] += pg8::bf_lo(w.z); sum[5] += pg8::bf_hi(w.z); sum[6] += pg8::bf_lo(w.w); sum[7] += pg8::bf_hi(w.w); }
-                for (int i = 0; i < 16; ++i) {
-                    const int t = t0 + i; const int lo_ = t - h < 0 ? 0 : t - h, hi_ = t + h > SEQ ? SEQ : t + h;
-                    const float inv = 1.0f / (float)(hi_ - lo_);
-                    const u32x4 w = *(const u32x4*)(U + (size_t)t * DM);
-                    u32x4 o;
-                    o.x = pg8::cvt_pk_bf16(sum[0] * inv - pg8::bf_lo(w.x), sum[1] * inv - pg8::bf_hi(w.x)); o.y = pg8::cvt_pk_bf16(sum[2] * inv - pg8::bf_lo(w.y), sum[3] * inv - pg8::bf_hi(w.y));
-                    o.z = pg8::cvt_pk_bf16(sum[4] * inv - pg8::bf_lo(w.z), sum[5] * inv - pg8::bf_hi(w.z)); o.w = pg8::cvt_pk_bf16(sum[6] * inv - pg8::bf_lo(w.w), sum[7] * inv - pg8::bf_hi(w.w));
-                    *(u32x4*)(Db + (size_t)(rowb + t) * DM + c0) = o;
-                    if (t + h < SEQ) { const u32x4 q = *(const u32x4*)(U + (size_t)(t + h) * DM);
-                        sum[0] += pg8::bf_lo(q.x); sum[1] += pg8::bf_hi(q.x); sum[2] += pg8::bf_lo(q.y); sum[3] += pg8::bf_hi(q.y); sum[4] += pg8::bf_lo(q.z); sum[5] += pg8::bf_hi(q.z); sum[6] += pg8::bf_lo(q.w); sum[7] += pg8::bf_hi(q.w); }
-                    if (t - h >= 0) { const u32x4 q = *(const u32x4*)(U + (size_t)(t - h) * DM);
-                        sum[0] -= pg8::bf_lo(q.x); sum[1] -= pg8::bf_hi(q.x); sum[2] -= pg8::bf_lo(q.y); sum[3] -= pg8::bf_hi(q.y); sum[4] -= pg8::bf_lo(q.z); sum[5] -= pg8::bf_hi(q.z); sum[6] -= pg8::bf_lo(q.w); sum[7] -= pg8::bf_hi(q.w); }
+                const u32x4 zz = (u32x4){0u, 0u, 0u, 0u};
+#define ACC8(sg, q) do { sum[0] sg pg8::bf_lo(q.x); sum[1] sg pg8::bf_hi(q.x); sum[2] sg pg8::bf_lo(q.y); sum[3] sg pg8::bf_hi(q.y); sum[4] sg pg8::bf_lo(q.z); sum[5] sg pg8::bf_hi(q.z); sum[6] sg pg8::bf_lo(q.w); sum[7] sg pg8::bf_hi(q.w); } while (0)
+                for (int i0 = 0; i0 < 16; i0 += 4) {
+                    u32x4 wt[4], qa[4], qs[4];
+#pragma unroll
+                    for (int j = 0; j < 4; ++j) { const int t = t0 + i0 + j;
+                        wt[j] = *(const u32x4*)(U + (size_t)t * DM);
+                        qa[j] = (t + h < SEQ) ? *(const u32x4*)(U + (size_t)(t + h) * DM) : zz;
+                        qs[j] = (t - h >= 0) ? *(const u32x4*)(U + (size_t)(t - h) * DM) : zz; }
+#pragma unroll
+                    for (int j = 0; j < 4; ++j) { const int t = t0 + i0 + j; const int lo_ = t - h < 0 ? 0 : t - h, hi_ = t + h > SEQ ? SEQ : t + h;
+                        const float inv = 1.0f / (float)(hi_ - lo_);
+                        const u32x4 w = wt[j];
+                        u32x4 o;
+                        o.x = pg8::cvt_pk_bf16(sum[0] * inv - pg8::bf_lo(w.x), sum[1] * inv - pg8::bf_hi(w.x)); o.y = pg8::cvt_pk_bf16(sum[2] * inv - pg8::bf_lo(w.y), sum[3] * inv - pg8::bf_hi(w.y));
+                        o.z = pg8::cvt_pk_bf16(sum[4] * inv - pg8::bf_lo(w.z), sum[5] * inv - pg8::bf_hi(w.z)); o.w = pg8::cvt_pk_bf16(sum[6] * inv - pg8::bf_lo(w.w), sum[7] * inv - pg8::bf_hi(w.w));
+                        *(u32x4*)(Db + (size_t)(rowb + t) * DM + c0) = o;
+                        ACC8(+=, qa[j]); ACC8(-=, qs[j]); }
                 }
+#undef ACC8
             } else {
                 const int c0 = (chunk - 256) * 8;
                 const bf16_t* U = UL + (size_t)rowb * DM + c0;
                 f32x4 w0[4], w1[4];
 #pragma unroll
-                for (int k = 0; k < 4; ++k) { w0[k] = *(const f32x4*)(a.conv_w + k * DM + c0); w1[k] = *(const f32x4*)(a.conv_w + k * DM + c0 + 4); }
-                const f32x4 b0 = *(const f32x4*)(a.conv_b + c0), b1 = *(const f32x4*)(a.conv_b + c0 + 4);
+                for (int k = 0; k < 4; ++k) { w0[k] = *(const f32x4*)(ka->conv_w + k * DM + c0); w1[k] = *(const f32x4*)(ka->conv_w + k * DM + c0 + 4); }
+                const f32x4 b0 = *(const f32x4*)(ka->conv_b + c0), b1 = *(const f32x4*)(ka->conv_b + c0 + 4);
                 const u32x4 zz = (u32x4){0u, 0u, 0u, 0u};
                 u32x4 r0 = (t0 - 2 >= 0) ? *(const u32x4*)(U + (size_t)(t0 - 2) * DM) : zz;
                 u32x4 r1 = (t0 - 1 >= 0) ? *(const u32x4*)(U + (size_t)(t0 - 1) * DM) : zz;
                 u32x4 r2 = *(const u32x4*)(U + (size_t)t0 * DM);
-                for (int i = 0; i < 16; ++i) {
-                    const int t = t0 + i;
-                    const u32x4 r3 = (t + 1 < SEQ) ? *(const u32x4*)(U + (size_t)(t + 1) * DM) : zz;
-                    f32x4 y0 = b0, y1 = b1;
+                for (int i0 = 0; i0 < 16; i0 += 4) {
+                    u32x4 rn[4];
+#pragma unroll
+                    for (int j = 0; j < 4; ++j) { const int t = t0 + i0 + j; rn[j] = (t + 1 < SEQ) ? *(const u32x4*)(U + (size_t)(t + 1) * DM) : zz; }
+#pragma unroll
+                    for (int j = 0; j < 4; ++j) { const int t = t0 + i0 + j;
+                        const u32x4 r3 = rn[j];
+                        f32x4 y0 = b0, y1 = b1;
 #define CONV_TAP(rk, k) do { y0 += (f32x4){pg8::bf_lo(rk.x), pg8::bf_hi(rk.x), pg8::bf_lo(rk.y), pg8::bf_hi(rk.y)} * w0[k]; y1 += (f32x4){pg8::bf_lo(rk.z), pg8::bf_hi(rk.z), pg8::bf_lo(rk.w), pg8::bf_hi(rk.w)} * w1[k]; } while (0)
-                    CONV_TAP(r0, 0); CONV_TAP(r1, 1); CONV_TAP(r2, 2); CONV_TAP(r3, 3);
+                        CONV_TAP(r0, 0); CONV_TAP(r1, 1); CONV_TAP(r2, 2); CONV_TAP(r3, 3);
 #undef CONV_TAP
-                    u32x4 o; o.x = pg8::cvt_pk_bf16(y0[0], y0[1]); o.y = pg8::cvt_pk_bf16(y0[2], y0[3]); o.z = pg8::cvt_pk_bf16(y1[0], y1[1]); o.w = pg8::cvt_pk_bf16(y1[2], y1[3]);
-                    *(u32x4*)(XCb + (size_t)(rowb + t) * DM + c0) = o;
-                    r0 = r1; r1 = r2; r2 = r3;
+                        u32x4 o; o.x = pg8::cvt_pk_bf16(y0[0], y0[1]); o.y = pg8::cvt_pk_bf16(y0[2], y0[3]); o.z = pg8::cvt_pk_bf16(y1[0], y1[1]); o.w = pg8::cvt_pk_bf16(y1[2], y1[3]);
+                        *(u32x4*)(XCb + (size_t)(rowb + t) * DM + c0) = o;
+                        r0 = r1; r1 = r2; r2 = r3; }
                 }
             }
         }
-        for (int it = gw; it < 32 * 128; it += NGW) transpose_matrix(a.w_ff1, DM, FF, W1T, DM, it, scr, lane);
+        for (int it = gw; it < 32 * 128; it += NGW) transpose_matrix(ka->w_ff1, DM, FF, W1T, DM, it, scr, lane);
     }
     SEAM(2);
-    if (IN(3)) {
+    if (IN(3)) { KARGS();
         { pg8::Gemm g{Db, PoolT, DM, 512, 8, 2, 512}; pg8::StaticOrder S; S.init(32, 8, G, bx);
-          pg8::EpiB<0> E{YY, 2 * DM, a.pool_scale};
+          pg8::EpiB<0> E{YY, 2 * DM, ka->pool_scale};
           pg8::gemm_phase<pg8::EpiB<0>>(lds, g, S, E); }
         { pg8::Gemm g{XCb, WgT, DM, 256, 4, 4, 256}; pg8::StaticOrder S; S.init(32, 32, G, bx);
-          pg8::EpiGate<1> E{XCb, GGb, YY, a.lru_ba, a.lru_bx, KC, AGG};
+          pg8::EpiGate<1> E{XCb, GGb, YY, ka->lru_ba, ka->lru_bx, KC, AGG};
           pg8::gemm_phase<pg8::EpiGate<1>>(lds, g, S, E); }
     }
     SEAM(3);
-    if (IN(4)) {
+    if (IN(4)) { KARGS();
         pg8::Gemm g{XCb, WgT, DM, 256, 4, 4, 256}; pg8::StaticOrder S; S.init(32, 32, G, bx);
-        pg8::EpiGate<2> E{XCb, GGb, YY, a.lru_ba, a.lru_bx, KC, AGG};
+        pg8::EpiGate<2> E{XCb, GGb, YY, ka->lru_ba, ka->lru_bx, KC, AGG};
         pg8::gemm_phase<pg8::EpiGate<2>>(lds, g, S, E);
     }
     SEAM(4);
-    if (IN(5)) {
+    if (IN(5)) { KARGS();
         pg8::Gemm g{YY, WupT, 2 * DM, 2 * DM, 2 * DM / 64, 1, 0}; pg8::StaticOrder S; S.init(32, 8, G, bx);
         pg8::EpiMerge E{GAb, GBb, Mb};
         pg8::gemm_phase<pg8::EpiMerge>(lds, g, S, E);
     }
     SEAM(5);
-    if (IN(6)) {
+    if (IN(6)) { KARGS();
         pg8::Gemm g{Mb, WoutT, DM, DM, DM / 64, 1, 0}; pg8::StaticOrder S; S.init(32, 8, G, bx);
-        pg8::EpiRes E{a.x, V1, a.b_out, DN_ALPHA};
+        pg8::EpiRes E{ka->x, V1, ka->b_out, DN_ALPHA};
         pg8::gemm_phase<pg8::EpiRes>(lds, g, S, E);
     }
     SEAM(6);
-    if (IN(7)) {
+    if (IN(7)) { KARGS();
         THREAD_IDS();
-        ln_rows(V1, a.ln1_g, a.ln1_b, X1, X1B, gw, NGW, lane);
-        for (int it = gw; it < 128 * 32; it += NGW) transpose_matrix(a.w_ff2, FF, DM, W2T, FF, it, scr, lane);
+        ln_rows(V1, ka->ln1_g, ka->ln1_b, X1, X1B, gw, NGW, lane);
+        for (int it = gw; it < 128 * 32; it += NGW) transpose_matrix(ka->w_ff2, FF, DM, W2T, FF, it, scr, lane);
     }
     SEAM(7);
-    if (IN(8)) {
+    if (IN(8)) { KARGS();
         pg8::Gemm g{X1B, W1T, DM, DM, DM / 64, 1, 0}; pg8::StaticOrder S; S.init(32, FF / 256, G, bx);
-        pg8::EpiB<1> E{Hb, FF, a.b_ff1};
+        pg8::EpiB<1> E{Hb, FF, ka->b_ff1};
         pg8::gemm_phase<pg8::EpiB<1>>(lds, g, S, E);
     }
     SEAM(8);
-    if (IN(9)) {
+    if (IN(9)) { KARGS();
         pg8::Gemm g{Hb, W2T, FF, FF, FF / 64, 1, 0}; pg8::StaticOrder S; S.init(32, 8, G, bx);
-        pg8::EpiRes E{X1, V2, a.b_ff2, DN_ALPHA};
+        pg8::EpiRes E{X1, V2, ka->b_ff2, DN_ALPHA};
         pg8::gemm_phase<pg8::EpiRes>(lds, g, S, E);
     }
     SEAM(9);
-    if (IN(10)) { THREAD_IDS(); ln_rows(V2, a.ln2_g, a.ln2_b, a.out, nullptr, gw, NGW, lane); }
+    if (IN(10)) { KARGS(); THREAD_IDS(); ln_rows(V2, ka->ln2_g, ka->ln2_b, ka->out, nullptr, gw, NGW, lane); }
 #undef IN
 #undef SEAM
 }
@@ -655,6 +684,9 @@
     void* args[] = {&a};
     hipError_t e = hipLaunchCooperativeKernel((const void*)fwd_kernel, dim3(grid), dim3(512), args, LDS_BYTES, stream);
     if (e != hipSuccess) fprintf(stderr, "cooperative launch failed: %s (grid %d)\n", hipGetErrorString(e), grid);
+#ifdef PROBE_MASK
+    for (int p = 0; p < NPHASE; ++p) if ((PROBE_MASK >> p) & 1) { a.ph_lo = p; a.ph_hi = p + 1; hipLaunchKernelGGL(fwd_kernel, dim3(grid), dim3(512), LDS_BYTES, stream, a); }
+#endif
 #else
     for (int p = 0; p < NPHASE; ++p) { a.ph_lo = p; a.ph_hi = p + 1; hipLaunchKernelGGL(fwd_kernel, dim3(grid), dim3(512), LDS_BYTES, stream, a); }
 #endif
```

Result: faster. 1.282 ms (-6.4%).
